# Optimization experiments

Measured on AMD Instinct MI355X. Metric: run time of the kernel, lower is better.

Reference implementation:

```python
"""Hybrid decoder layer: parallel token mixers (sliding-window GQA with sinks + chunked GLA) merged by per-channel sigmoid gates, followed by a causal ConvFFN, with adaLN conditioning on every sub-layer.

Inputs:  x (BATCH, SEQ, D_MODEL) float32, c (BATCH, D_MODEL) float32, plus parameters (per-layer ones stacked on a leading DEPTH axis; rel_bias_table is shared by all layers).
Output:  (BATCH, SEQ, D_MODEL).
"""
import math
import jax, jax.numpy as jnp
from jax import lax

D_MODEL = 2048
BATCH = 4
SEQ = 4096
DEPTH = 1

N_Q_HEADS = 16
N_KV_HEADS = 4
HEAD_DIM = 64
WINDOW = 128
ATTN_BLOCK = 128
N_BUCKETS = 32
MAX_DISTANCE = 128
GLA_HEADS = 4
GLA_DK = D_MODEL // 2 // GLA_HEADS
GLA_DV = D_MODEL // GLA_HEADS
GLA_LOWRANK = 16
GLA_NORMALIZER = 16.0
GLA_CHUNK = 64
D_FF = 5632
CONV_WIDTH = 3
EPS = 1e-6
NEG_INF = -1e30

ATTN_Q_W = N_Q_HEADS * HEAD_DIM
ATTN_KV_W = N_KV_HEADS * HEAD_DIM
GLA_K_W = GLA_HEADS * GLA_DK
GLA_V_W = GLA_HEADS * GLA_DV
IN_SPLITS = (ATTN_Q_W, ATTN_KV_W, ATTN_KV_W, GLA_K_W, GLA_K_W, GLA_V_W, GLA_V_W, GLA_LOWRANK, D_MODEL, D_MODEL)
D_IN = sum(IN_SPLITS)


def rms_norm(x, gain):
    xf = x.astype(jnp.float32)
    y = xf * lax.rsqrt(jnp.mean(xf * xf, axis=-1, keepdims=True) + EPS)
    return (y * gain.astype(jnp.float32)).astype(x.dtype)


def modulate(h, shift, scale):
    return h * (1 + scale[:, None, :]) + shift[:, None, :]


def t5_bucket(dist):
    """Unidirectional T5 bucket for dist = query_pos - key_pos >= 0."""
    max_exact = N_BUCKETS // 2
    d = jnp.maximum(dist, 0)
    large = max_exact + (jnp.log(jnp.maximum(d, 1).astype(jnp.float32) / max_exact)
                         / math.log(MAX_DISTANCE / max_exact) * (N_BUCKETS - max_exact)).astype(jnp.int32)
    large = jnp.minimum(large, N_BUCKETS - 1)
    return jnp.where(d < max_exact, d, large)


def sliding_window_attention(q, k, v, q_gain, k_gain, sinks, rel_bias_table):
    """q: (B,S,Hq,Dh); k, v: (B,S,Hkv,Dh) -> (B,S,Hq*Dh). Key t' visible to query t iff 0 <= t - t' < WINDOW."""
    B, S = q.shape[0], q.shape[1]
    nb = S // ATTN_BLOCK
    G = N_Q_HEADS // N_KV_HEADS
    f32 = jnp.float32
    q = rms_norm(q, q_gain)
    k = rms_norm(k, k_gain)
    qb = q.reshape(B, nb, ATTN_BLOCK, N_KV_HEADS, G, HEAD_DIM)

    def band(t):
        tb = t.reshape(B, nb, ATTN_BLOCK, N_KV_HEADS, HEAD_DIM)
        prev = jnp.pad(tb, ((0, 0), (1, 0), (0, 0), (0, 0), (0, 0)))[:, :-1]
        return jnp.concatenate([prev, tb], axis=2)

    kb, vb = band(k), band(v)
    scores = jnp.einsum('bnqhgd,bnkhd->bhgnqk', qb, kb, preferred_element_type=f32) * (HEAD_DIM ** -0.5)

    i = jnp.arange(ATTN_BLOCK)[:, None]
    j = jnp.arange(2 * ATTN_BLOCK)[None, :]
    dist = i + ATTN_BLOCK - j
    in_window = (dist >= 0) & (dist < WINDOW)
    first_block = (jnp.arange(nb) == 0)[:, None, None]
    valid = in_window[None] & ~(first_block & (j < ATTN_BLOCK)[None])

    bias = rel_bias_table[t5_bucket(dist)].astype(f32)
    bias = bias.transpose(2, 0, 1).reshape(N_KV_HEADS, G, 1, ATTN_BLOCK, 2 * ATTN_BLOCK)
    scores = jnp.where(valid, scores + bias, NEG_INF)

    sink = sinks.astype(f32).reshape(N_KV_HEADS, G, 1, 1, 1)
    m = jnp.maximum(jnp.max(scores, axis=-1, keepdims=True), sink)
    p = jnp.exp(scores - m)
    probs = p / (jnp.sum(p, axis=-1, keepdims=True) + jnp.exp(sink - m))
    out = jnp.einsum('bhgnqk,bnkhd->bnqhgd', probs.astype(vb.dtype), vb)
    return out.reshape(B, S, ATTN_Q_W).astype(q.dtype)


def gated_linear_attention(q, k, v, gk_log, out_gate, o_gain):
    """GLA: S_t = diag(alpha_t) S_{t-1} + k_t v_t^T, o_t = q_t S_t, chunked.
    q, k, gk_log: (B,S,H,dk); v, out_gate: (B,S,H,dv) -> (B,S,H*dv)."""
    B, S = q.shape[0], q.shape[1]
    nc = S // GLA_CHUNK
    C = GLA_CHUNK
    f32 = jnp.float32

    def chunk(t):
        return t.astype(f32).reshape(B, nc, C, GLA_HEADS, t.shape[-1]).transpose(0, 3, 1, 2, 4)

    qc = chunk(q) * (GLA_DK ** -0.5)
    kc = chunk(k)
    vc = chunk(v)
    g = jnp.cumsum(chunk(gk_log), axis=3)
    g_last = g[:, :, :, -1:, :]
    q_dec = qc * jnp.exp(g)
    k_inv = kc * jnp.exp(-g)
    k_to_end = kc * jnp.exp(g_last - g)

    causal = jnp.tril(jnp.ones((C, C), dtype=bool))
    A = jnp.where(causal, jnp.einsum('bhnid,bhnjd->bhnij', q_dec, k_inv), 0.0)
    o_intra = jnp.einsum('bhnij,bhnjv->bhniv', A, vc)

    def step(state, inp):
        qd, kte, vv, decay = inp
        o = jnp.einsum('bhcd,bhdv->bhcv', qd, state)
        state = decay[..., None] * state + jnp.einsum('bhcd,bhcv->bhdv', kte, vv)
        return state, o

    xs = (jnp.moveaxis(q_dec, 2, 0), jnp.moveaxis(k_to_end, 2, 0), jnp.moveaxis(vc, 2, 0),
          jnp.moveaxis(jnp.exp(g_last[:, :, :, 0, :]), 2, 0))
    state0 = jnp.zeros((B, GLA_HEADS, GLA_DK, GLA_DV), f32)
    _, o_inter = lax.scan(step, state0, xs)
    o = o_intra + jnp.moveaxis(o_inter, 0, 2)
    o = o.transpose(0, 2, 3, 1, 4).reshape(B, S, GLA_HEADS, GLA_DV)
    o = rms_norm(o, o_gain) * jax.nn.silu(out_gate.astype(f32))
    return o.reshape(B, S, GLA_V_W).astype(q.dtype)


def conv_ffn(h, w_up, conv_w, conv_b, w_down):
    """Up-projection -> causal depthwise conv (width 3) over positions -> SiLU-gated product -> down-projection."""
    S = h.shape[1]
    u = h @ w_up
    up = jnp.pad(u, ((0, 0), (CONV_WIDTH - 1, 0), (0, 0)))
    y = conv_b
    for tap in range(CONV_WIDTH):
        y = y + conv_w[tap] * up[:, tap:tap + S]
    a, b = jnp.split(y, 2, axis=-1)
    return (jax.nn.silu(a) * b) @ w_down


def setup_inputs(seed: int = 0) -> dict:
    key = jax.random.key(seed)
    ks = jax.random.split(key, 24)
    f32 = jnp.float32
    L, D = DEPTH, D_MODEL

    def nrm(k, shape, scale):
        return jax.random.normal(k, shape, f32) * scale

    return {
        "x": nrm(ks[0], (BATCH, SEQ, D), 1.0),
        "c": nrm(ks[1], (BATCH, D), 1.0),
        "rel_bias_table": nrm(ks[2], (N_BUCKETS, N_Q_HEADS), 0.5),
        "w_ada": nrm(ks[3], (L, D, 6 * D), D ** -0.5),
        "b_ada": nrm(ks[4], (L, 6 * D), 0.02),
        "norm1_gain": 1.0 + nrm(ks[5], (L, D), 0.02),
        "w_in": nrm(ks[6], (L, D, D_IN), D ** -0.5),
        "q_norm_gain": 1.0 + nrm(ks[7], (L, HEAD_DIM), 0.02),
        "k_norm_gain": 1.0 + nrm(ks[8], (L, HEAD_DIM), 0.02),
        "attn_sinks": nrm(ks[9], (L, N_Q_HEADS), 0.5),
        "w_gk_up": nrm(ks[10], (L, GLA_LOWRANK, GLA_K_W), GLA_LOWRANK ** -0.5),
        "b_gk": nrm(ks[11], (L, GLA_K_W), 0.02),
        "gla_norm_gain": 1.0 + nrm(ks[12], (L, GLA_DV), 0.02),
        "w_branch_attn": nrm(ks[13], (L, ATTN_Q_W, D), ATTN_Q_W ** -0.5),
        "w_branch_gla": nrm(ks[14], (L, GLA_V_W, D), GLA_V_W ** -0.5),
        "w_out": nrm(ks[15], (L, D, D), D ** -0.5),
        "norm2_gain": 1.0 + nrm(ks[16], (L, D), 0.02),
        "w_ffn_up": nrm(ks[17], (L, D, 2 * D_FF), D ** -0.5),
        "ffn_conv_w": nrm(ks[18], (L, CONV_WIDTH, 2 * D_FF), CONV_WIDTH ** -0.5),
        "ffn_conv_b": nrm(ks[19], (L, 2 * D_FF), 0.02),
        "w_ffn_down": nrm(ks[20], (L, D_FF, D), D_FF ** -0.5),
    }


def reference(x, c, rel_bias_table, w_ada, b_ada, norm1_gain, w_in, q_norm_gain, k_norm_gain,
              attn_sinks, w_gk_up, b_gk, gla_norm_gain, w_branch_attn, w_branch_gla, w_out,
              norm2_gain, w_ffn_up, ffn_conv_w, ffn_conv_b, w_ffn_down):
    B, S = x.shape[0], x.shape[1]
    offsets = []
    acc = 0
    for width in IN_SPLITS[:-1]:
        acc += width
        offsets.append(acc)
    c_act = jax.nn.silu(c)

    for l in range(DEPTH):
        mod = c_act @ w_ada[l] + b_ada[l]
        shift1, scale1, gate1, shift2, scale2, gate2 = jnp.split(mod, 6, axis=-1)

        h = modulate(rms_norm(x, norm1_gain[l]), shift1, scale1)
        proj = h @ w_in[l]
        aq, ak, av, gq, gk, gv, gr, glr, ga, gb = jnp.split(proj, offsets, axis=-1)

        y_attn = sliding_window_attention(
            aq.reshape(B, S, N_Q_HEADS, HEAD_DIM),
            ak.reshape(B, S, N_KV_HEADS, HEAD_DIM),
            av.reshape(B, S, N_KV_HEADS, HEAD_DIM),
            q_norm_gain[l], k_norm_gain[l], attn_sinks[l], rel_bias_table)

        gk_log = jax.nn.log_sigmoid((glr @ w_gk_up[l] + b_gk[l]).astype(jnp.float32)) / GLA_NORMALIZER
        y_gla = gated_linear_attention(
            gq.reshape(B, S, GLA_HEADS, GLA_DK),
            gk.reshape(B, S, GLA_HEADS, GLA_DK),
            gv.reshape(B, S, GLA_HEADS, GLA_DV),
            gk_log.reshape(B, S, GLA_HEADS, GLA_DK),
            gr.reshape(B, S, GLA_HEADS, GLA_DV),
            gla_norm_gain[l])

        merged = (jax.nn.sigmoid(ga) * (y_attn @ w_branch_attn[l])
                  + jax.nn.sigmoid(gb) * (y_gla @ w_branch_gla[l]))
        x = x + gate1[:, None, :] * (merged @ w_out[l])

        h2 = modulate(rms_norm(x, norm2_gain[l]), shift2, scale2)
        x = x + gate2[:, None, :] * conv_ffn(h2, w_ffn_up[l], ffn_conv_w[l], ffn_conv_b[l], w_ffn_down[l])
    return x
```

## Files before the change

kernel.hip:

```cpp
#include <hip/hip_runtime.h>
#include <hip/hip_cooperative_groups.h>
#include <cstdio>
#include <cstdint>
namespace cg = cooperative_groups;

namespace pg8 {
#define PG8_LAS __attribute__((address_space(3)))
typedef unsigned short bf16_t;
typedef short bf16x8 __attribute__((ext_vector_type(8)));
typedef float f32x4 __attribute__((ext_vector_type(4)));
typedef unsigned u32x4 __attribute__((ext_vector_type(4)));
constexpr int BM = 256, BK = 64, HALF = 128, HTB = HALF * BK * 2, STAGE_BYTES = 8 * HTB, NXCD = 8, WGM = 4;

__host__ __device__ __forceinline__ int lds_byte(int r, int c) { const int st = (r >> 4) * 2 + (c >> 5), rr = r & 15, cc = c & 31, ob = rr * 64 + cc * 2; return st * 1024 + (ob ^ (((ob >> 9) & 1) << 5)); }
__host__ __device__ __forceinline__ void stage_rc(int b, int& R, int& C) { const int st = b / 1024, sb = b % 1024, swz = sb ^ (((sb >> 9) & 1) << 5); R = (st >> 1) * 16 + swz / 64; C = (st & 1) * 32 + (swz % 64) / 2; }
__host__ __device__ __forceinline__ int perm32(int rho) { const int n = rho >> 4, i = rho & 15; return 8 * (i >> 2) + 4 * n + (i & 3); }

struct Unit { int pm, pn; };
struct Gemm { const bf16_t* A; const bf16_t* Bt; int M, N, K; };

struct StaticOrder {
    int nM, nN, nwg, G, c, wgm;
    __host__ __device__ void init(int M, int N, int G_, int c_, int wgm_ = WGM) { nM = M / BM; nN = N / BM; nwg = nM * nN; G = G_; c = c_; wgm = wgm_; }
    __host__ __device__ bool next(int i, Unit& u) const {
        const long L = (long)i * G + c; if (L >= nwg) return false;
        int wgid = (int)L; { const int q = nwg / NXCD, r = nwg % NXCD, xcd = wgid % NXCD, off = wgid / NXCD; wgid = (xcd < r ? xcd * (q + 1) : r * (q + 1) + (xcd - r) * q) + off; }
        const int nig = wgm * nN, gid = wgid / nig, fm = gid * wgm, gsz = (nM - fm) < wgm ? (nM - fm) : wgm;
        u.pm = fm + ((wgid % nig) % gsz); u.pn = (wgid % nig) / gsz; return true;
    }
};

__device__ __forceinline__ unsigned cvt_pk_bf16(float lo, float hi) { unsigned r; asm volatile("v_cvt_pk_bf16_f32 %0, %1, %2" : "=v"(r) : "v"(lo), "v"(hi)); return r; }

template <class Epi, class Sched, bool ALIGN_EPI = false, bool SP2 = false>
__device__ __forceinline__ void gemm_phase(PG8_LAS unsigned char* lds, const Gemm g, const Sched& S, const Epi& E) {
    const int tid = threadIdx.x, wid = __builtin_amdgcn_readfirstlane(tid >> 6), lane = tid & 63, wr = wid >> 2, wc = wid & 3, fr = lane & 15, fq = lane >> 4;
    const int K = g.K, nt = K / BK;
    unsigned voffA[2], voffB[2];
#pragma unroll
    for (int i = 0; i < 2; ++i) { int R, C; stage_rc(tid * 16 + i * 8192, R, C); const int Rb = 64 * (R >> 5) + (Epi::PERM ? perm32(R & 31) : (R & 31));
        const int Ra = Epi::ROWP ? ((R & 64) + 4 * (R & 15) + ((R >> 4) & 3)) : R;
        voffA[i] = (unsigned)(Ra * K + C) * 2u; voffB[i] = (unsigned)(Rb * K + C) * 2u; }
    const size_t kstep = (size_t)(BK * 2);
    const size_t hstep = (size_t)HALF * K * 2;
    const size_t hstepB = (size_t)32 * K * 2;
    const size_t tstep = (size_t)BM * K * 2;
    const unsigned ldsw = (unsigned)wid * 1024u;
    const int aoff = lds_byte(wr * 64 + fr, fq * 8), boff = lds_byte(wc * 32 + fr, fq * 8);
#define PG8_SA(b, h) (((b) * 2 + (h)) * HTB)
#define PG8_SB(b, h) ((4 + (b) * 2 + (h)) * HTB)
#define PG8_STAGE(bufoff, gbase, voff) do { _Pragma("unroll") for (int _i = 0; _i < 2; ++_i) \
        __builtin_amdgcn_global_load_lds((const unsigned*)((const char*)(gbase) + (voff)[_i]), (PG8_LAS unsigned*)(lds + (bufoff) + ldsw + _i * 8192), 16, 0, 0); } while (0)
#define PG8_LDA(dst, b, h) do { _Pragma("unroll") for (int m = 0; m < 4; ++m) _Pragma("unroll") for (int k = 0; k < 2; ++k) dst[m][k] = *(const PG8_LAS bf16x8*)(lds + PG8_SA(b, h) + aoff + m * 2048 + k * 1024); } while (0)
#define PG8_LDB(dst, b, h) do { _Pragma("unroll") for (int n = 0; n < 2; ++n) _Pragma("unroll") for (int k = 0; k < 2; ++k) dst[n][k] = *(const PG8_LAS bf16x8*)(lds + PG8_SB(b, h) + boff + n * 2048 + k * 1024); } while (0)
#define PG8_MMA(ai, bj, At, Bt) do { __builtin_amdgcn_s_setprio(1); _Pragma("unroll") for (int m = 0; m < 4; ++m) _Pragma("unroll") for (int n = 0; n < 2; ++n) _Pragma("unroll") for (int k = 0; k < 2; ++k) \
        acc[ai][bj][m][n] = __builtin_amdgcn_mfma_f32_16x16x32_bf16(Bt[n][k], At[m][k], acc[ai][bj][m][n], 0, 0, 0); __builtin_amdgcn_s_setprio(0); } while (0)
#define PG8_WAIT_V(n) asm volatile("s_waitcnt vmcnt(" #n ")" ::: "memory")
#define PG8_WAIT_L(n) asm volatile("s_waitcnt lgkmcnt(" #n ")" ::: "memory")
#define PG8_BAR __builtin_amdgcn_s_barrier()
#define PG8_SCHED __builtin_amdgcn_sched_barrier(0)
    Unit cur, nxt; int ui = 0;
    if (!S.next(0, cur)) return;
    f32x4 acc[2][2][4][2];
#pragma unroll
    for (int a = 0; a < 2; ++a)
#pragma unroll
        for (int b = 0; b < 2; ++b)
#pragma unroll
            for (int m = 0; m < 4; ++m)
#pragma unroll
                for (int n = 0; n < 2; ++n) acc[a][b][m][n] = (f32x4){0.f, 0.f, 0.f, 0.f};
    bf16x8 At[4][2], B0[2][2], B1[2][2];
    const char* cA = (const char*)g.A + (size_t)cur.pm * tstep; const char* cB = (const char*)g.Bt + (size_t)cur.pn * tstep;
    if constexpr (SP2) {
        PG8_STAGE(PG8_SB(0, 0), cB, voffB); PG8_STAGE(PG8_SB(0, 1), cB + hstepB, voffB); PG8_STAGE(PG8_SA(0, 0), cA, voffA); PG8_STAGE(PG8_SA(0, 1), cA + hstep, voffA);
        if (wr == 1) PG8_BAR;
        PG8_WAIT_V(2); PG8_BAR;
        PG8_STAGE(PG8_SB(1, 0), cB + kstep, voffB); PG8_STAGE(PG8_SA(1, 0), cA + kstep, voffA); PG8_STAGE(PG8_SB(1, 1), cB + hstepB + kstep, voffB);
        PG8_WAIT_V(6); PG8_BAR;
    } else {
        PG8_STAGE(PG8_SB(0, 0), cB, voffB); PG8_STAGE(PG8_SA(0, 0), cA, voffA); PG8_STAGE(PG8_SB(0, 1), cB + hstepB, voffB); PG8_STAGE(PG8_SA(0, 1), cA + hstep, voffA);
        if (wr == 1) PG8_BAR;
        PG8_WAIT_V(4); PG8_BAR;
        PG8_STAGE(PG8_SB(1, 0), cB + kstep, voffB); PG8_STAGE(PG8_SA(1, 0), cA + kstep, voffA); PG8_STAGE(PG8_SB(1, 1), cB + hstepB + kstep, voffB);
        PG8_WAIT_V(6); PG8_BAR;
    }
    for (;;) {
        const bool has_next = S.next(ui + 1, nxt);
        const char* nA = has_next ? (const char*)g.A + (size_t)nxt.pm * tstep : cA; const char* nB = has_next ? (const char*)g.Bt + (size_t)nxt.pn * tstep : cB;
        for (int t = 0; t < nt; t += 2) {
            const bool last = (t == nt - 2);
            const char* a1 = cA + (size_t)(t + 1) * kstep;
            const char* a2 = last ? nA : cA + (size_t)(t + 2) * kstep; const char* b2 = last ? nB : cB + (size_t)(t + 2) * kstep;
            const char* a3 = a2 + kstep; const char* b3 = b2 + kstep;
            if constexpr (SP2) {
            PG8_LDB(B0, 0, 0); PG8_LDB(B1, 0, 1); PG8_SCHED; PG8_LDA(At, 0, 0); PG8_STAGE(PG8_SA(1, 1), a1 + hstep, voffA);
            PG8_WAIT_V(8); PG8_WAIT_L(0); PG8_BAR; PG8_MMA(0, 0, At, B0); PG8_MMA(0, 1, At, B1); PG8_BAR; PG8_SCHED;
            PG8_LDA(At, 0, 1); PG8_STAGE(PG8_SB(0, 0), b2, voffB); PG8_STAGE(PG8_SB(0, 1), b2 + hstepB, voffB); PG8_STAGE(PG8_SA(0, 0), a2, voffA);
            PG8_WAIT_V(8); PG8_WAIT_L(0); PG8_BAR; PG8_MMA(1, 0, At, B0); PG8_MMA(1, 1, At, B1); PG8_BAR; PG8_SCHED;
            PG8_LDB(B0, 1, 0); PG8_LDB(B1, 1, 1); PG8_SCHED; PG8_LDA(At, 1, 0); PG8_STAGE(PG8_SA(0, 1), a2 + hstep, voffA);
            PG8_WAIT_V(8); PG8_WAIT_L(0); PG8_BAR; PG8_MMA(0, 0, At, B0); PG8_MMA(0, 1, At, B1); PG8_BAR; PG8_SCHED;
            PG8_LDA(At, 1, 1); PG8_STAGE(PG8_SB(1, 0), b3, voffB); PG8_STAGE(PG8_SB(1, 1), b3 + hstepB, voffB); PG8_STAGE(PG8_SA(1, 0), a3, voffA);
            PG8_WAIT_V(8); PG8_WAIT_L(0); PG8_BAR; PG8_MMA(1, 0, At, B0); PG8_MMA(1, 1, At, B1); PG8_BAR; PG8_SCHED;
            } else {
            PG8_LDB(B0, 0, 0); PG8_SCHED; PG8_LDA(At, 0, 0); PG8_STAGE(PG8_SA(1, 1), a1 + hstep, voffA);
            PG8_WAIT_L(8); PG8_BAR; PG8_WAIT_L(0); PG8_MMA(0, 0, At, B0); PG8_BAR; PG8_SCHED;
            PG8_LDB(B1, 0, 1); PG8_STAGE(PG8_SB(0, 0), b2, voffB);
            PG8_BAR; PG8_WAIT_L(0); PG8_MMA(0, 1, At, B1); PG8_BAR;
            PG8_LDA(At, 0, 1); PG8_STAGE(PG8_SA(0, 0), a2, voffA);
            PG8_BAR; PG8_WAIT_L(0); PG8_MMA(1, 0, At, B0); PG8_BAR; PG8_SCHED;
            PG8_STAGE(PG8_SB(0, 1), b2 + hstepB, voffB);
            PG8_WAIT_V(6); PG8_BAR; PG8_MMA(1, 1, At, B1); PG8_BAR;
            PG8_LDB(B0, 1, 0); PG8_SCHED; PG8_LDA(At, 1, 0); PG8_STAGE(PG8_SA(0, 1), a2 + hstep, voffA);
            PG8_WAIT_L(8); PG8_BAR; PG8_WAIT_L(0); PG8_MMA(0, 0, At, B0); PG8_BAR; PG8_SCHED;
            PG8_LDB(B1, 1, 1); PG8_STAGE(PG8_SB(1, 0), b3, voffB);
            PG8_BAR; PG8_WAIT_L(0); PG8_MMA(0, 1, At, B1); PG8_BAR;
            PG8_LDA(At, 1, 1); PG8_STAGE(PG8_SA(1, 0), a3, voffA);
            PG8_BAR; PG8_WAIT_L(0); PG8_MMA(1, 0, At, B0); PG8_BAR; PG8_SCHED;
            PG8_STAGE(PG8_SB(1, 1), b3 + hstepB, voffB);
            PG8_WAIT_V(6); PG8_BAR; PG8_MMA(1, 1, At, B1); PG8_BAR;
            }
        }
        if constexpr (ALIGN_EPI) { if (wr == 0) PG8_BAR; }
        E(acc, cur, wr, wc, fr, fq);
        if (!has_next) break;
#pragma unroll
        for (int a = 0; a < 2; ++a)
#pragma unroll
            for (int b = 0; b < 2; ++b)
#pragma unroll
                for (int m = 0; m < 4; ++m)
#pragma unroll
                    for (int n = 0; n < 2; ++n) acc[a][b][m][n] = (f32x4){0.f, 0.f, 0.f, 0.f};
        cur = nxt; cA = nA; cB = nB; ++ui;
        if constexpr (ALIGN_EPI) { if (wr == 1) PG8_BAR; }
    }
    PG8_WAIT_V(0);
    if constexpr (!ALIGN_EPI) { if (wr == 0) PG8_BAR; }
    PG8_BAR;
#undef PG8_SA
#undef PG8_SB
#undef PG8_STAGE
#undef PG8_LDA
#undef PG8_LDB
#undef PG8_MMA
#undef PG8_WAIT_V
#undef PG8_WAIT_L
#undef PG8_BAR
#undef PG8_SCHED
}
struct Gemm2 { const bf16_t* A0; const bf16_t* B0; int K0; const bf16_t* A1; const bf16_t* B1; int K1; };
template <class Epi, class Sched>
__device__ __forceinline__ void gemm_phase2(PG8_LAS unsigned char* lds, const Gemm2 g, const Sched& S, const Epi& E) {
    const int tid = threadIdx.x, wid = __builtin_amdgcn_readfirstlane(tid >> 6), lane = tid & 63, wr = wid >> 2, wc = wid & 3, fr = lane & 15, fq = lane >> 4;
    unsigned vA0[2], vB0[2], vA1[2], vB1[2];
#pragma unroll
    for (int i = 0; i < 2; ++i) { int R, C; stage_rc(tid * 16 + i * 8192, R, C); const int Rb = 64 * (R >> 5) + (Epi::PERM ? perm32(R & 31) : (R & 31));
        vA0[i] = (unsigned)(R * g.K0 + C) * 2u; vB0[i] = (unsigned)(Rb * g.K0 + C) * 2u; vA1[i] = (unsigned)(R * g.K1 + C) * 2u; vB1[i] = (unsigned)(Rb * g.K1 + C) * 2u; }
    const size_t kstep = (size_t)(BK * 2);
    const size_t hA0 = (size_t)HALF * g.K0 * 2, hB0 = (size_t)32 * g.K0 * 2, ts0 = (size_t)BM * g.K0 * 2;
    const size_t hA1 = (size_t)HALF * g.K1 * 2, hB1 = (size_t)32 * g.K1 * 2, ts1 = (size_t)BM * g.K1 * 2;
    const unsigned ldsw = (unsigned)wid * 1024u;
    const int aoff = lds_byte(wr * 64 + fr, fq * 8), boff = lds_byte(wc * 32 + fr, fq * 8);
#define PG8_SA(b, h) (((b) * 2 + (h)) * HTB)
#define PG8_SB(b, h) ((4 + (b) * 2 + (h)) * HTB)
#define PG8_STAGE(bufoff, gbase, voff) do { _Pragma("unroll") for (int _i = 0; _i < 2; ++_i) \
        __builtin_amdgcn_global_load_lds((const unsigned*)((const char*)(gbase) + (voff)[_i]), (PG8_LAS unsigned*)(lds + (bufoff) + ldsw + _i * 8192), 16, 0, 0); } while (0)
#define PG8_LDA(dst, b, h) do { _Pragma("unroll") for (int m = 0; m < 4; ++m) _Pragma("unroll") for (int k = 0; k < 2; ++k) dst[m][k] = *(const PG8_LAS bf16x8*)(lds + PG8_SA(b, h) + aoff + m * 2048 + k * 1024); } while (0)
#define PG8_LDB(dst, b, h) do { _Pragma("unroll") for (int n = 0; n < 2; ++n) _Pragma("unroll") for (int k = 0; k < 2; ++k) dst[n][k] = *(const PG8_LAS bf16x8*)(lds + PG8_SB(b, h) + boff + n * 2048 + k * 1024); } while (0)
#define PG8_MMA(ai, bj, At, Bt) do { __builtin_amdgcn_s_setprio(1); _Pragma("unroll") for (int m = 0; m < 4; ++m) _Pragma("unroll") for (int n = 0; n < 2; ++n) _Pragma("unroll") for (int k = 0; k < 2; ++k) \
        acc[ai][bj][m][n] = __builtin_amdgcn_mfma_f32_16x16x32_bf16(Bt[n][k], At[m][k], acc[ai][bj][m][n], 0, 0, 0); __builtin_amdgcn_s_setprio(0); } while (0)
#define PG8_WAIT_V(n) asm volatile("s_waitcnt vmcnt(" #n ")" ::: "memory")
#define PG8_WAIT_L(n) asm volatile("s_waitcnt lgkmcnt(" #n ")" ::: "memory")
#define PG8_BAR __builtin_amdgcn_s_barrier()
#define PG8_SCHED __builtin_amdgcn_sched_barrier(0)
    Unit cur, nxt; int ui = 0, seg = 0;
    if (!S.next(0, cur)) return;
    f32x4 acc[2][2][4][2];
#pragma unroll
    for (int a = 0; a < 2; ++a)
#pragma unroll
        for (int b = 0; b < 2; ++b)
#pragma unroll
            for (int m = 0; m < 4; ++m)
#pragma unroll
                for (int n = 0; n < 2; ++n) acc[a][b][m][n] = (f32x4){0.f, 0.f, 0.f, 0.f};
    bf16x8 At[4][2], B0[2][2], B1[2][2];
    const char* cA = (const char*)g.A0 + (size_t)cur.pm * ts0; const char* cB = (const char*)g.B0 + (size_t)cur.pn * ts0;
    unsigned cvA[2] = {vA0[0], vA0[1]}, cvB[2] = {vB0[0], vB0[1]}; size_t chA = hA0, chB = hB0; int nt = g.K0 / BK;
    PG8_STAGE(PG8_SB(0, 0), cB, cvB); PG8_STAGE(PG8_SB(0, 1), cB + chB, cvB); PG8_STAGE(PG8_SA(0, 0), cA, cvA); PG8_STAGE(PG8_SA(0, 1), cA + chA, cvA);
    if (wr == 1) PG8_BAR;
    PG8_WAIT_V(2); PG8_BAR;
    PG8_STAGE(PG8_SB(1, 0), cB + kstep, cvB); PG8_STAGE(PG8_SA(1, 0), cA + kstep, cvA); PG8_STAGE(PG8_SB(1, 1), cB + chB + kstep, cvB);
    PG8_WAIT_V(6); PG8_BAR;
    for (;;) {
        bool has_next = true; const char* nA; const char* nB; unsigned nvA[2], nvB[2]; size_t nhA, nhB; int nnt;
        if (seg == 0) { nA = (const char*)g.A1 + (size_t)cur.pm * ts1; nB = (const char*)g.B1 + (size_t)cur.pn * ts1; nvA[0] = vA1[0]; nvA[1] = vA1[1]; nvB[0] = vB1[0]; nvB[1] = vB1[1]; nhA = hA1; nhB = hB1; nnt = g.K1 / BK; }
        else { has_next = S.next(ui + 1, nxt);
            if (has_next) { nA = (const char*)g.A0 + (size_t)nxt.pm * ts0; nB = (const char*)g.B0 + (size_t)nxt.pn * ts0; nvA[0] = vA0[0]; nvA[1] = vA0[1]; nvB[0] = vB0[0]; nvB[1] = vB0[1]; nhA = hA0; nhB = hB0; nnt = g.K0 / BK; }
            else { nA = cA; nB = cB; nvA[0] = cvA[0]; nvA[1] = cvA[1]; nvB[0] = cvB[0]; nvB[1] = cvB[1]; nhA = chA; nhB = chB; nnt = nt; } }
        for (int t = 0; t < nt; t += 2) {
            const bool last = (t == nt - 2);
            const char* a1 = cA + (size_t)(t + 1) * kstep;
            const char* a2 = last ? nA : cA + (size_t)(t + 2) * kstep; const char* b2 = last ? nB : cB + (size_t)(t + 2) * kstep;
            const char* a3 = a2 + kstep; const char* b3 = b2 + kstep;
            unsigned xA[2], xB[2]; xA[0] = last ? nvA[0] : cvA[0]; xA[1] = last ? nvA[1] : cvA[1]; xB[0] = last ? nvB[0] : cvB[0]; xB[1] = last ? nvB[1] : cvB[1];
            const size_t xhA = last ? nhA : chA, xhB = last ? nhB : chB;
            PG8_LDB(B0, 0, 0); PG8_LDB(B1, 0, 1); PG8_SCHED; PG8_LDA(At, 0, 0); PG8_STAGE(PG8_SA(1, 1), a1 + chA, cvA);
            PG8_WAIT_V(8); PG8_WAIT_L(0); PG8_BAR; PG8_MMA(0, 0, At, B0); PG8_MMA(0, 1, At, B1); PG8_BAR; PG8_SCHED;
            PG8_LDA(At, 0, 1); PG8_STAGE(PG8_SB(0, 0), b2, xB); PG8_STAGE(PG8_SB(0, 1), b2 + xhB, xB); PG8_STAGE(PG8_SA(0, 0), a2, xA);
            PG8_WAIT_V(8); PG8_WAIT_L(0); PG8_BAR; PG8_MMA(1, 0, At, B0); PG8_MMA(1, 1, At, B1); PG8_BAR; PG8_SCHED;
            PG8_LDB(B0, 1, 0); PG8_LDB(B1, 1, 1); PG8_SCHED; PG8_LDA(At, 1, 0); PG8_STAGE(PG8_SA(0, 1), a2 + xhA, xA);
            PG8_WAIT_V(8); PG8_WAIT_L(0); PG8_BAR; PG8_MMA(0, 0, At, B0); PG8_MMA(0, 1, At, B1); PG8_BAR; PG8_SCHED;
            PG8_LDA(At, 1, 1); PG8_STAGE(PG8_SB(1, 0), b3, xB); PG8_STAGE(PG8_SB(1, 1), b3 + xhB, xB); PG8_STAGE(PG8_SA(1, 0), a3, xA);
            PG8_WAIT_V(8); PG8_WAIT_L(0); PG8_BAR; PG8_MMA(1, 0, At, B0); PG8_MMA(1, 1, At, B1); PG8_BAR; PG8_SCHED;
        }
        if (wr == 0) PG8_BAR;
        if (seg == 0) E.mid(acc, cur, wr, wc, fr, fq); else E(acc, cur, wr, wc, fr, fq);
        if (seg == 1 && !has_next) break;
        if (seg == 1) {
#pragma unroll
            for (int a = 0; a < 2; ++a)
#pragma unroll
                for (int b = 0; b < 2; ++b)
#pragma unroll
                    for (int m = 0; m < 4; ++m)
#pragma unroll
                        for (int n = 0; n < 2; ++n) acc[a][b][m][n] = (f32x4){0.f, 0.f, 0.f, 0.f};
            cur = nxt; ++ui; }
        seg ^= 1; cA = nA; cB = nB; cvA[0] = nvA[0]; cvA[1] = nvA[1]; cvB[0] = nvB[0]; cvB[1] = nvB[1]; chA = nhA; chB = nhB; nt = nnt;
        if (wr == 1) PG8_BAR;
    }
    PG8_WAIT_V(0);
    PG8_BAR;
#undef PG8_SA
#undef PG8_SB
#undef PG8_STAGE
#undef PG8_LDA
#undef PG8_LDB
#undef PG8_MMA
#undef PG8_WAIT_V
#undef PG8_WAIT_L
#undef PG8_BAR
#undef PG8_SCHED
}
}

#define P2_WGM 4
#define P7_WGM 4
#define P8_WGM 4
#define P10_WGM 8
#define P12_WGM 4
#ifndef PG8_SP2V
#define PG8_SP2V true
#endif
typedef unsigned short bf16;
typedef float f32x4 __attribute__((ext_vector_type(4)));
typedef unsigned u32x4 __attribute__((ext_vector_type(4)));
typedef unsigned u32x2 __attribute__((ext_vector_type(2)));
#define LAS __attribute__((address_space(3)))
constexpr int NWAVES = 8, NT_BLK = 512;
constexpr int DM = 2048, BATCH = 4, SEQ = 4096, M = BATCH * SEQ;
constexpr int D_IN = 11792, NIN_PAD = 12032;
constexpr int DFF = 5632, NUP = 2 * DFF;
constexpr int NMOD = 6 * DM;
constexpr float EPS = 1e-6f;
constexpr int ADA_KS = 32;

constexpr size_t MiB = 1u << 20;
constexpr size_t WS_MODP = 64 * 1024;
constexpr size_t WS_MODF = 0 * MiB + 65536;
constexpr size_t WS_WIN  = 2 * MiB;
constexpr size_t WS_YATT = 2 * MiB;
constexpr size_t WS_XN   = 49 * MiB;
constexpr size_t WS_O    = 182 * MiB;
constexpr size_t WS_AM = 34 * MiB, WS_DEC = 42 * MiB, WS_QD = 49 * MiB, WS_KTET = 81 * MiB;
constexpr size_t WS_WBA  = 113 * MiB, WS_WBG = 117 * MiB, WS_WOUT = 125 * MiB;
constexpr size_t WS_GLR  = 133 * MiB;
constexpr size_t WS_AQ = 134 * MiB, WS_AK = 166 * MiB, WS_AV = 174 * MiB, WS_GQ = 182 * MiB, WS_GK = 214 * MiB;
constexpr size_t WS_GV = 246 * MiB, WS_GR = 310 * MiB;
constexpr size_t WS_MODP2 = 502 * MiB;
constexpr size_t WS_M1   = 49 * MiB;
constexpr size_t WS_MRG  = 310 * MiB;
constexpr size_t WS_WUP  = 374 * MiB;
constexpr size_t WS_WDN  = 418 * MiB;
constexpr size_t WS_ACT  = 113 * MiB;
constexpr size_t WS_HALO = 290 * MiB;
constexpr size_t WS_X1B  = 440 * MiB;
constexpr size_t WS_END  = 512 * MiB;

constexpr int LDS_BYTES = 163840;

__device__ __forceinline__ float bf2f(unsigned v) { return __uint_as_float(v << 16); }
__device__ __forceinline__ unsigned f2bf(float f) { unsigned u = __float_as_uint(f); return (u + 0x7fffu + ((u >> 16) & 1u)) >> 16; }
typedef float f32x2_t __attribute__((ext_vector_type(2))); typedef __bf16 bf16x2_t __attribute__((ext_vector_type(2)));
__device__ __forceinline__ unsigned pk2(float lo, float hi) { f32x2_t v = {lo, hi}; bf16x2_t b = __builtin_convertvector(v, bf16x2_t); return __builtin_bit_cast(unsigned, b); }
__device__ __forceinline__ float sigmoidf_(float x) { return __builtin_amdgcn_rcpf(1.f + __builtin_amdgcn_exp2f(-1.4426950408889634f * x)); }
__device__ __forceinline__ float wave_sum(float v) {
#pragma unroll
    for (int o = 1; o < 64; o <<= 1) v += __shfl_xor(v, o);
    return v;
}
__device__ __forceinline__ void unpack8(const u32x4 w, float (&f)[8]) {
    f[0] = bf2f(w.x & 0xffffu); f[1] = bf2f(w.x >> 16); f[2] = bf2f(w.y & 0xffffu); f[3] = bf2f(w.y >> 16);
    f[4] = bf2f(w.z & 0xffffu); f[5] = bf2f(w.z >> 16); f[6] = bf2f(w.w & 0xffffu); f[7] = bf2f(w.w >> 16);
}

__device__ __forceinline__ void unpack8u(const u32x2 w, float (&f)[8]) {
    const float k = 1.0f / 255.0f;
    f[0] = (float)(w.x & 0xffu) * k; f[1] = (float)((w.x >> 8) & 0xffu) * k; f[2] = (float)((w.x >> 16) & 0xffu) * k; f[3] = (float)(w.x >> 24) * k;
    f[4] = (float)(w.y & 0xffu) * k; f[5] = (float)((w.y >> 8) & 0xffu) * k; f[6] = (float)((w.y >> 16) & 0xffu) * k; f[7] = (float)(w.y >> 24) * k;
}
using pg8::Unit;
struct EpiInProj {
    static constexpr bool PERM = true; static constexpr bool ROWP = false;
    bf16 *AQ, *AK, *AV, *GQ, *GK, *GV, *GR; unsigned char *GA, *GB; float* GLR; const float *qg, *kg;
    __device__ __forceinline__ void operator()(const f32x4 (&acc)[2][2][4][2], const Unit& u, int wr, int wc, int fr, int fq) const {
        const int pn = u.pn; const int rowb = u.pm * 256 + wr * 64 + fr; const int cw = 64 * wc + 8 * fq;
        if (pn < 5) {
            bf16* dst; int ld; const float* gain; float sc;
            if (pn < 4) { dst = AQ + pn * 256; ld = 1024; gain = qg; sc = 0.125f; } else { dst = AK; ld = 256; gain = kg; sc = 1.f; }
            f32x4 g[2][2];
#pragma unroll
            for (int bj = 0; bj < 2; ++bj)
#pragma unroll
                for (int n = 0; n < 2; ++n) g[bj][n] = *(const f32x4*)(gain + 32 * bj + 8 * fq + 4 * n) * sc;
#pragma unroll
            for (int ai = 0; ai < 2; ++ai)
#pragma unroll
                for (int m = 0; m < 4; ++m) {
                    float ss = 0.f;
#pragma unroll
                    for (int bj = 0; bj < 2; ++bj)
#pragma unroll
                        for (int n = 0; n < 2; ++n) { const f32x4 v = acc[ai][bj][m][n]; ss += (v[0] * v[0] + v[1] * v[1]) + (v[2] * v[2] + v[3] * v[3]); }
                    ss += __shfl_xor(ss, 16); ss += __shfl_xor(ss, 32);
                    const float r = 1.0f / sqrtf(ss * (1.f / 64.f) + EPS);
                    bf16* rowp = dst + (size_t)(rowb + ai * 128 + m * 16) * ld + cw;
#pragma unroll
                    for (int bj = 0; bj < 2; ++bj) { const f32x4 v0 = acc[ai][bj][m][0] * r * g[bj][0], v1 = acc[ai][bj][m][1] * r * g[bj][1];
                        u32x4 w; w.x = pk2(v0[0], v0[1]); w.y = pk2(v0[2], v0[3]); w.z = pk2(v1[0], v1[1]); w.w = pk2(v1[2], v1[3]);
                        *(u32x4*)(rowp + 32 * bj) = w; }
                }
        } else if (pn == 46) {
            if (wc == 0 && fq < 2) {
#pragma unroll
                for (int ai = 0; ai < 2; ++ai)
#pragma unroll
                    for (int m = 0; m < 4; ++m) { float* rowp = GLR + (size_t)(rowb + ai * 128 + m * 16) * 16 + 8 * fq;
                        *(f32x4*)(rowp) = acc[ai][0][m][0]; *(f32x4*)(rowp + 4) = acc[ai][0][m][1]; }
            }
        } else {
            bf16* dst; int ld; int act;
            if (pn == 5)       { dst = AV; ld = 256; act = 0; }
            else if (pn < 10)  { dst = GQ + (pn - 6) * 256;  ld = 1024; act = 1; }
            else if (pn < 14)  { dst = GK + (pn - 10) * 256; ld = 1024; act = 0; }
            else if (pn < 22)  { dst = GV + (pn - 14) * 256; ld = 2048; act = 0; }
            else if (pn < 30)  { dst = GR + (pn - 22) * 256; ld = 2048; act = 2; }
            else {
                unsigned char* d8 = (pn < 38) ? GA + (pn - 30) * 256 : GB + (pn - 38) * 256;
#pragma unroll
                for (int ai = 0; ai < 2; ++ai)
#pragma unroll
                    for (int m = 0; m < 4; ++m) { unsigned char* rowp = d8 + (size_t)(rowb + ai * 128 + m * 16) * 2048 + cw;
#pragma unroll
                        for (int bj = 0; bj < 2; ++bj) { unsigned q[8];
#pragma unroll
                            for (int e = 0; e < 4; ++e) { q[e] = (unsigned)fmaxf(1.0f, rintf(255.0f * sigmoidf_(acc[ai][bj][m][0][e]))); q[4 + e] = (unsigned)fmaxf(1.0f, rintf(255.0f * sigmoidf_(acc[ai][bj][m][1][e]))); }
                            u32x2 w; w.x = q[0] | (q[1] << 8) | (q[2] << 16) | (q[3] << 24); w.y = q[4] | (q[5] << 8) | (q[6] << 16) | (q[7] << 24);
                            *(u32x2*)(rowp + 32 * bj) = w; } }
                return; }
#pragma unroll
            for (int ai = 0; ai < 2; ++ai)
#pragma unroll
                for (int m = 0; m < 4; ++m) { bf16* rowp = dst + (size_t)(rowb + ai * 128 + m * 16) * ld + cw;
#pragma unroll
                    for (int bj = 0; bj < 2; ++bj) { f32x4 v0 = acc[ai][bj][m][0], v1 = acc[ai][bj][m][1];
                        if (act == 1) { v0 = v0 * 0.0625f; v1 = v1 * 0.0625f; }
                        else if (act >= 2) {
#pragma unroll
                            for (int e = 0; e < 4; ++e) { const float s0 = sigmoidf_(v0[e]), s1 = sigmoidf_(v1[e]); v0[e] = (act == 2) ? v0[e] * s0 : s0; v1[e] = (act == 2) ? v1[e] * s1 : s1; } }
                        u32x4 w; w.x = pk2(v0[0], v0[1]); w.y = pk2(v0[2], v0[3]); w.z = pk2(v1[0], v1[1]); w.w = pk2(v1[2], v1[3]);
                        *(u32x4*)(rowp + 32 * bj) = w; } }
        }
    }
};
template <int MODE  > struct EpiBf16Gate {
    static constexpr bool PERM = true; static constexpr bool ROWP = false;
    bf16* O; int ldc; const bf16* G; const bf16* ADD;
    __device__ __forceinline__ void operator()(const f32x4 (&acc)[2][2][4][2], const Unit& u, int wr, int wc, int fr, int fq) const {
        const int rowb = u.pm * 256 + wr * 64 + fr; const int col0 = u.pn * 256 + 64 * wc + 8 * fq;
#pragma unroll
        for (int ai = 0; ai < 2; ++ai)
#pragma unroll
            for (int m = 0; m < 4; ++m) { const size_t ro = (size_t)(rowb + ai * 128 + m * 16) * ldc + col0;
#pragma unroll
                for (int bj = 0; bj < 2; ++bj) { float v[8];
#pragma unroll
                    for (int e = 0; e < 4; ++e) { v[e] = acc[ai][bj][m][0][e]; v[4 + e] = acc[ai][bj][m][1][e]; }
                    if (MODE >= 1) { float gg[8]; unpack8(*(const u32x4*)(G + ro + 32 * bj), gg);
#pragma unroll
                        for (int e = 0; e < 8; ++e) v[e] *= gg[e]; }
                    if (MODE == 2) { float aa[8]; unpack8(*(const u32x4*)(ADD + ro + 32 * bj), aa);
#pragma unroll
                        for (int e = 0; e < 8; ++e) v[e] += aa[e]; }
                    u32x4 w; w.x = pk2(v[0], v[1]); w.y = pk2(v[2], v[3]); w.z = pk2(v[4], v[5]); w.w = pk2(v[6], v[7]);
                    *(u32x4*)(O + ro + 32 * bj) = w; } }
    }
};
struct EpiRes {
    static constexpr bool PERM = false; static constexpr bool ROWP = false;
    const float* base; float* out; const float* gate; int row_base;
    __device__ __forceinline__ void operator()(const f32x4 (&acc)[2][2][4][2], const Unit& u, int wr, int wc, int fr, int fq) const {
        const int rowb = u.pm * 256 + wr * 64 + fr; const int col0 = u.pn * 256 + 64 * wc + 4 * fq;
        const int b = (row_base + u.pm * 256) >> 12;
        f32x4 gv[2][2];
#pragma unroll
        for (int bj = 0; bj < 2; ++bj)
#pragma unroll
            for (int n = 0; n < 2; ++n) gv[bj][n] = *(const f32x4*)(gate + (size_t)b * NMOD + col0 + 32 * bj + 16 * n);
#pragma unroll
        for (int ai = 0; ai < 2; ++ai)
#pragma unroll
            for (int m = 0; m < 4; ++m) { const size_t ro = (size_t)(rowb + ai * 128 + m * 16) * DM + col0;
#pragma unroll
                for (int bj = 0; bj < 2; ++bj)
#pragma unroll
                    for (int n = 0; n < 2; ++n) { const f32x4 bs = *(const f32x4*)(base + ro + 32 * bj + 16 * n);
                        *(f32x4*)(out + ro + 32 * bj + 16 * n) = bs + gv[bj][n] * acc[ai][bj][m][n]; } }
    }
};

struct EpiResToBf16 {
    static constexpr bool PERM = true; static constexpr bool ROWP = false;
    const float* base; bf16* out; const float* gate;
    __device__ __forceinline__ void operator()(const f32x4 (&acc)[2][2][4][2], const Unit& u, int wr, int wc, int fr, int fq) const {
        const int rowb = u.pm * 256 + wr * 64 + fr; const int col0 = u.pn * 256 + 64 * wc + 8 * fq;
        const int b = (u.pm * 256) >> 12;
        f32x4 gv[2][2];
#pragma unroll
        for (int bj = 0; bj < 2; ++bj)
#pragma unroll
            for (int n = 0; n < 2; ++n) gv[bj][n] = *(const f32x4*)(gate + (size_t)b * NMOD + col0 + 32 * bj + 4 * n);
#pragma unroll
        for (int ai = 0; ai < 2; ++ai)
#pragma unroll
            for (int m = 0; m < 4; ++m) { const size_t ro = (size_t)(rowb + ai * 128 + m * 16) * DM + col0;
#pragma unroll
                for (int bj = 0; bj < 2; ++bj) { const f32x4 b0 = *(const f32x4*)(base + ro + 32 * bj), b1 = *(const f32x4*)(base + ro + 32 * bj + 4);
                    const f32x4 v0 = b0 + gv[bj][0] * acc[ai][bj][m][0], v1 = b1 + gv[bj][1] * acc[ai][bj][m][1];
                    u32x4 w; w.x = pk2(v0[0], v0[1]); w.y = pk2(v0[2], v0[3]); w.z = pk2(v1[0], v1[1]); w.w = pk2(v1[2], v1[3]);
                    *(u32x4*)(out + ro + 32 * bj) = w; } }
    }
};
struct EpiResFromBf16 {
    static constexpr bool PERM = false; static constexpr bool ROWP = false;
    const bf16* base; float* out; const float* gate;
    __device__ __forceinline__ void operator()(const f32x4 (&acc)[2][2][4][2], const Unit& u, int wr, int wc, int fr, int fq) const {
        const int rowb = u.pm * 256 + wr * 64 + fr; const int col0 = u.pn * 256 + 64 * wc + 4 * fq;
        const int b = (u.pm * 256) >> 12;
        f32x4 gv[2][2];
#pragma unroll
        for (int bj = 0; bj < 2; ++bj)
#pragma unroll
            for (int n = 0; n < 2; ++n) gv[bj][n] = *(const f32x4*)(gate + (size_t)b * NMOD + col0 + 32 * bj + 16 * n);
#pragma unroll
        for (int ai = 0; ai < 2; ++ai)
#pragma unroll
            for (int m = 0; m < 4; ++m) { const size_t ro = (size_t)(rowb + ai * 128 + m * 16) * DM + col0;
#pragma unroll
                for (int bj = 0; bj < 2; ++bj)
#pragma unroll
                    for (int n = 0; n < 2; ++n) { const u32x2 bw = *(const u32x2*)(base + ro + 32 * bj + 16 * n);
                        const f32x4 bs = (f32x4){bf2f(bw.x & 0xffffu), bf2f(bw.x >> 16), bf2f(bw.y & 0xffffu), bf2f(bw.y >> 16)};
                        *(f32x4*)(out + ro + 32 * bj + 16 * n) = bs + gv[bj][n] * acc[ai][bj][m][n]; } }
    }
};
__device__ __forceinline__ f32x4 dpp_shr1(f32x4 old, f32x4 v) { f32x4 r;
#pragma unroll
    for (int e = 0; e < 4; ++e) r[e] = __int_as_float(__builtin_amdgcn_update_dpp(__float_as_int(old[e]), __float_as_int(v[e]), 0x111, 0xf, 0xf, false)); return r; }
struct EpiConvGate {
    static constexpr bool PERM = true; static constexpr bool ROWP = true;
    bf16* ACT; float* HALO; const float* cw; const float* cb; LAS float* xch;
    __device__ __forceinline__ void operator()(const f32x4 (&acc)[2][2][4][2], const Unit& u, int wr, int wc, int fr, int fq) const {
        const int pm = u.pm, pn = u.pn;
        if (fr == 15) {
#pragma unroll
            for (int ai = 0; ai < 2; ++ai)
#pragma unroll
                for (int bj = 0; bj < 2; ++bj)
#pragma unroll
                    for (int n = 0; n < 2; ++n) { LAS float* d = xch + (((ai * 2 + wr) * 4 + wc) * 2) * 64 + 32 * bj + 8 * fq + 4 * n;
                        *(LAS f32x4*)(d) = acc[ai][bj][2][n]; *(LAS f32x4*)(d + 64) = acc[ai][bj][3][n]; }
        }
        { const int colh = pn * 256 + 64 * wc + 8 * fq;
          if (wr == 0 && fr == 0) {
#pragma unroll
            for (int bj = 0; bj < 2; ++bj)
#pragma unroll
                for (int n = 0; n < 2; ++n) { *(f32x4*)(HALO + (size_t)(pm * 4 + 0) * NUP + colh + 32 * bj + 4 * n) = acc[0][bj][0][n]; *(f32x4*)(HALO + (size_t)(pm * 4 + 1) * NUP + colh + 32 * bj + 4 * n) = acc[0][bj][1][n]; }
          }
          if (wr == 1 && fr == 15) {
#pragma unroll
            for (int bj = 0; bj < 2; ++bj)
#pragma unroll
                for (int n = 0; n < 2; ++n) { *(f32x4*)(HALO + (size_t)(pm * 4 + 2) * NUP + colh + 32 * bj + 4 * n) = acc[1][bj][2][n]; *(f32x4*)(HALO + (size_t)(pm * 4 + 3) * NUP + colh + 32 * bj + 4 * n) = acc[1][bj][3][n]; }
          } }
        asm volatile("s_waitcnt lgkmcnt(0)" ::: "memory"); __builtin_amdgcn_s_barrier(); asm volatile("" ::: "memory");
#pragma unroll
        for (int n = 0; n < 2; ++n) {
            const int j0 = 128 * pn + 32 * wc + 8 * fq + 4 * n;
            f32x4 wa[3], wb[3];
#pragma unroll
            for (int tap = 0; tap < 3; ++tap) { wa[tap] = *(const f32x4*)(cw + (size_t)tap * NUP + j0); wb[tap] = *(const f32x4*)(cw + (size_t)tap * NUP + DFF + j0); }
            const f32x4 ba = *(const f32x4*)(cb + j0), bb = *(const f32x4*)(cb + DFF + j0);
#pragma unroll
            for (int ai = 0; ai < 2; ++ai) {
                f32x4 a62 = (f32x4){0.f, 0.f, 0.f, 0.f}, a63 = a62, b62 = a62, b63 = a62;
                if (wr == 1 || ai == 1) {
                    const int sai = (wr == 1) ? ai : ai - 1, swr = 1 - wr;
                    const LAS float* src = xch + (((sai * 2 + swr) * 4 + wc) * 2) * 64 + 8 * fq + 4 * n;
                    a62 = *(const LAS f32x4*)(src); a63 = *(const LAS f32x4*)(src + 64); b62 = *(const LAS f32x4*)(src + 32); b63 = *(const LAS f32x4*)(src + 96);
                }
                const f32x4 ua0 = acc[ai][0][0][n], ua1 = acc[ai][0][1][n], ua2 = acc[ai][0][2][n], ua3 = acc[ai][0][3][n];
                const f32x4 ub0 = acc[ai][1][0][n], ub1 = acc[ai][1][1][n], ub2 = acc[ai][1][2][n], ub3 = acc[ai][1][3][n];
                const f32x4 sa3 = dpp_shr1(a63, ua3), sa2 = dpp_shr1(a62, ua2), sb3 = dpp_shr1(b63, ub3), sb2 = dpp_shr1(b62, ub2);
                f32x4 ya[4], yb[4];
                ya[0] = ba + wa[2] * ua0 + wa[1] * sa3 + wa[0] * sa2; yb[0] = bb + wb[2] * ub0 + wb[1] * sb3 + wb[0] * sb2;
                ya[1] = ba + wa[2] * ua1 + wa[1] * ua0 + wa[0] * sa3; yb[1] = bb + wb[2] * ub1 + wb[1] * ub0 + wb[0] * sb3;
                ya[2] = ba + wa[2] * ua2 + wa[1] * ua1 + wa[0] * ua0; yb[2] = bb + wb[2] * ub2 + wb[1] * ub1 + wb[0] * ub0;
                ya[3] = ba + wa[2] * ua3 + wa[1] * ua2 + wa[0] * ua1; yb[3] = bb + wb[2] * ub3 + wb[1] * ub2 + wb[0] * ub1;
#pragma unroll
                for (int m = 0; m < 4; ++m) {
                    f32x4 r;
#pragma unroll
                    for (int e = 0; e < 4; ++e) r[e] = ya[m][e] * sigmoidf_(ya[m][e]) * yb[m][e];
                    const bool skip = (ai == 0) && (wr == 0) && (m < 2) && (fr == 0);
                    if (!skip) { u32x2 w; w.x = pk2(r[0], r[1]); w.y = pk2(r[2], r[3]);
                        *(u32x2*)(ACT + (size_t)(pm * 256 + ai * 128 + wr * 64 + 4 * fr + m) * DFF + j0) = w; }
                }
            }
        }
    }
};

struct EpiMerge {
    static constexpr bool PERM = true; static constexpr bool ROWP = false;
    bf16* O; const unsigned char* GA; const unsigned char* GB;
    __device__ __forceinline__ void mid(f32x4 (&acc)[2][2][4][2], const Unit& u, int wr, int wc, int fr, int fq) const {
        const int rowb = u.pm * 256 + wr * 64 + fr; const int col0 = u.pn * 256 + 64 * wc + 8 * fq;
#pragma unroll
        for (int ai = 0; ai < 2; ++ai)
#pragma unroll
            for (int m = 0; m < 4; ++m) { const size_t ro = (size_t)(rowb + ai * 128 + m * 16) * DM + col0;
#pragma unroll
                for (int bj = 0; bj < 2; ++bj) { float ga[8], gb[8]; unpack8u(*(const u32x2*)(GA + ro + 32 * bj), ga); unpack8u(*(const u32x2*)(GB + ro + 32 * bj), gb);
#pragma unroll
                    for (int e = 0; e < 4; ++e) { acc[ai][bj][m][0][e] *= ga[e] * __builtin_amdgcn_rcpf(gb[e]); acc[ai][bj][m][1][e] *= ga[4 + e] * __builtin_amdgcn_rcpf(gb[4 + e]); } } }
    }
    __device__ __forceinline__ void operator()(const f32x4 (&acc)[2][2][4][2], const Unit& u, int wr, int wc, int fr, int fq) const {
        const int rowb = u.pm * 256 + wr * 64 + fr; const int col0 = u.pn * 256 + 64 * wc + 8 * fq;
#pragma unroll
        for (int ai = 0; ai < 2; ++ai)
#pragma unroll
            for (int m = 0; m < 4; ++m) { const size_t ro = (size_t)(rowb + ai * 128 + m * 16) * DM + col0;
#pragma unroll
                for (int bj = 0; bj < 2; ++bj) { float gb[8]; unpack8u(*(const u32x2*)(GB + ro + 32 * bj), gb); float v[8];
#pragma unroll
                    for (int e = 0; e < 4; ++e) { v[e] = acc[ai][bj][m][0][e] * gb[e]; v[4 + e] = acc[ai][bj][m][1][e] * gb[4 + e]; }
                    u32x4 w; w.x = pk2(v[0], v[1]); w.y = pk2(v[2], v[3]); w.z = pk2(v[4], v[5]); w.w = pk2(v[6], v[7]);
                    *(u32x4*)(O + ro + 32 * bj) = w; } }
    }
};
template <int MAP  > __device__ __forceinline__ int dst_row(int n) {
    if (MAP == 1) { return n < 7680 ? n : (n < 7696 ? n + 4096 : n - 16); }
    if (MAP == 2) { const int half = n >= DFF ? 1 : 0, j = n - half * DFF; return 256 * (j >> 7) + 64 * ((j >> 5) & 3) + 32 * half + (j & 31); }
    return n;
}
template <int MAP> __device__ __forceinline__ void transpose_item(const float* W, int K, int N, bf16* WT, LAS float* scr, int item, int lane) {
    const int nblk = (N + 31) / 32, kb = item / nblk, nb = item % nblk, k0 = 64 * kb, n0 = 32 * nb;
    const int nn = n0 + (lane & 31); const bool ok = nn < N;
    float v[32];
    const float* wp = W + (size_t)(k0 + (lane >> 5)) * N + nn;
#pragma unroll
    for (int i = 0; i < 32; ++i) v[i] = ok ? wp[(size_t)(2 * i) * N] : 0.f;
#pragma unroll
    for (int i = 0; i < 32; ++i) scr[(2 * i + (lane >> 5)) * 33 + (lane & 31)] = v[i];
    asm volatile("s_waitcnt lgkmcnt(0)" ::: "memory");
    const int c = lane & 7;
#pragma unroll
    for (int j = 0; j < 4; ++j) { const int n = (lane >> 3) + 8 * j; const LAS float* s = scr + (8 * c) * 33 + n;
        u32x4 o; o.x = pk2(s[0 * 33], s[1 * 33]); o.y = pk2(s[2 * 33], s[3 * 33]); o.z = pk2(s[4 * 33], s[5 * 33]); o.w = pk2(s[6 * 33], s[7 * 33]);
        if (n0 + n < N) *(u32x4*)(WT + (size_t)dst_row<MAP>(n0 + n) * K + k0 + 8 * c) = o; }
    asm volatile("s_waitcnt lgkmcnt(0)" ::: "memory");
}

#define GAS __attribute__((address_space(1)))
#define XB_TMO      128
#define XB_XCNT(j)  (256  + 64 * (j))
#define XB_XSUB(j)  (1280 + 64 * (j))
#define XB_XGEN(j)  (2304 + 64 * (j))
#define XB_TOP      3328
#define XB_TOPGEN   3392
#define XCD_BAR_WORDS 3456
#define XB_SPIN_CAP (1u << 18)
__device__ __forceinline__ unsigned xb_ld(unsigned* p)              { return __hip_atomic_load(p, __ATOMIC_RELAXED, __HIP_MEMORY_SCOPE_AGENT); }
__device__ __forceinline__ unsigned xb_add(unsigned* p, unsigned v) { return __hip_atomic_fetch_add(p, v, __ATOMIC_RELAXED, __HIP_MEMORY_SCOPE_AGENT); }
__device__ __forceinline__ unsigned xb_xcc_id() { return (unsigned)__builtin_amdgcn_s_getreg((3 << 11) | 20) & 0xFu; }
#define XB_SPIN(cond, bar) do { unsigned _sp = 0; while (cond) { __builtin_amdgcn_s_sleep(1); \
    if ((++_sp & 255u) == 0u) { if (xb_ld(&(bar)[XB_TMO])) break; if (_sp > XB_SPIN_CAP) { atomicAdd(&(bar)[XB_TMO], 1u); break; } } } } while (0)
struct XcdBarrier { unsigned* bar; unsigned x; volatile LAS unsigned* st; };
__device__ __forceinline__ XcdBarrier xcd_barrier_post(unsigned* bar, volatile LAS unsigned* st) {
    XcdBarrier b; b.bar = bar; b.x = xb_xcc_id(); b.st = st;
    if (threadIdx.x == 0) (void)xb_add(&bar[XB_XCNT(b.x)], 1u);
    return b;
}
__device__ __forceinline__ void xcd_barrier_complete(unsigned* bar, unsigned x, unsigned& nloc, unsigned& nx) {
    const unsigned G = gridDim.x * gridDim.y * gridDim.z;
    unsigned sum, cnt, mine, sp = 0u;
    for (;;) {
        sum = 0u; cnt = 0u; mine = 0u;
#pragma unroll
        for (unsigned j = 0; j < 16; ++j) { const unsigned c = xb_ld(&bar[XB_XCNT(j)]); sum += c; cnt += (c > 0u) ? 1u : 0u; mine = (j == x) ? c : mine; }
        if (sum == G) break;
        __builtin_amdgcn_s_sleep(1);
        if ((++sp & 255u) == 0u) { if (xb_ld(&bar[XB_TMO])) break; if (sp > XB_SPIN_CAP) { atomicAdd(&bar[XB_TMO], 1u); break; } }
    }
    nloc = mine > 0u ? mine : 1u; nx = cnt > 0u ? cnt : 1u;
}
__device__ __forceinline__ void xcd_barrier(const XcdBarrier& b) {
    asm volatile("s_waitcnt vmcnt(0)" ::: "memory");
    __syncthreads();
    if (threadIdx.x == 0) {
        unsigned* bar = b.bar;
        __builtin_amdgcn_s_waitcnt(0);
        unsigned nloc = b.st[0], nx = b.st[1];
        if (nloc == 0u) { xcd_barrier_complete(bar, b.x, nloc, nx); b.st[0] = nloc; b.st[1] = nx; }
        const unsigned old = xb_add(&bar[XB_XSUB(b.x)], 1u);
        const unsigned gen = old / nloc;
        if (old + 1u == (gen + 1u) * nloc) {
            __builtin_amdgcn_fence(__ATOMIC_RELEASE, "agent");
            asm volatile("s_waitcnt vmcnt(0)" ::: "memory");
            const unsigned og = xb_add(&bar[XB_TOP], 1u);
            const unsigned tg = og / nx;
            if (og + 1u == (tg + 1u) * nx) xb_add(&bar[XB_TOPGEN], 1u);
            else XB_SPIN(xb_ld(&bar[XB_TOPGEN]) == tg, bar);
            __builtin_amdgcn_fence(__ATOMIC_ACQUIRE, "agent");
            xb_add(&bar[XB_XGEN(b.x)], 1u);
            asm volatile("s_waitcnt vmcnt(0)" ::: "memory");
        } else {
            XB_SPIN(xb_ld(&bar[XB_XGEN(b.x)]) == gen, bar);
            __builtin_amdgcn_fence(__ATOMIC_ACQUIRE, "agent");
            asm volatile("s_waitcnt vmcnt(0)" ::: "memory");
        }
    }
    __syncthreads();
}

struct Args {
    const float* in[21]; float* out; unsigned char* ws; int ph_lo, ph_hi;
};

__global__ void __launch_bounds__(NT_BLK, 2) fwd_kernel(Args a) {
    extern __shared__ __attribute__((aligned(16))) unsigned char lds_raw[];
    LAS unsigned char* lds = (LAS unsigned char*)lds_raw;
    volatile LAS unsigned* bst = (volatile LAS unsigned*)((LAS unsigned char*)lds_raw + (LDS_BYTES - 16));
    if (threadIdx.x < 2) bst[threadIdx.x] = 0u;
    __syncthreads();
    XcdBarrier xbar = xcd_barrier_post((unsigned*)a.ws, bst);
    const int tid = threadIdx.x, lane = tid & 63, wave = __builtin_amdgcn_readfirstlane(tid >> 6);
    const int G = gridDim.x, bx = blockIdx.x;
    const int gw = bx * NWAVES + wave, NGW = G * NWAVES;
    unsigned char* ws = a.ws;
    const float* x = a.in[0]; const float* cvec = a.in[1]; const float* relb = a.in[2]; const float* w_ada = a.in[3]; const float* b_ada = a.in[4];
    const float* g1 = a.in[5]; const float* w_in = a.in[6]; const float* qg = a.in[7]; const float* kg = a.in[8]; const float* sinks = a.in[9];
    const float* wgk = a.in[10]; const float* bgk = a.in[11]; const float* glag = a.in[12]; const float* wba = a.in[13]; const float* wbg = a.in[14];
    const float* wout = a.in[15]; const float* g2 = a.in[16]; const float* wup = a.in[17]; const float* convw = a.in[18]; const float* convb = a.in[19]; const float* wdn = a.in[20];
    float* out = a.out;
    float* MODP = (float*)(ws + WS_MODP2); float* MODF = (float*)(ws + WS_MODF);
    bf16* WIN_T = (bf16*)(ws + WS_WIN); bf16* WBA_T = (bf16*)(ws + WS_WBA); bf16* WBG_T = (bf16*)(ws + WS_WBG); bf16* WOUT_T = (bf16*)(ws + WS_WOUT);
    bf16* WUP_T = (bf16*)(ws + WS_WUP); bf16* WDN_T = (bf16*)(ws + WS_WDN);
    bf16* XN = (bf16*)(ws + WS_XN); bf16* OB = (bf16*)(ws + WS_O); bf16* YATT = (bf16*)(ws + WS_YATT);
    float* GLR = (float*)(ws + WS_GLR);
    bf16* AMg = (bf16*)(ws + WS_AM); float* DECg = (float*)(ws + WS_DEC); bf16* QDg = (bf16*)(ws + WS_QD); bf16* KTETg = (bf16*)(ws + WS_KTET);
    bf16* AQ = (bf16*)(ws + WS_AQ); bf16* AK = (bf16*)(ws + WS_AK); bf16* AV = (bf16*)(ws + WS_AV); bf16* GQ = (bf16*)(ws + WS_GQ); bf16* GK = (bf16*)(ws + WS_GK);
    bf16* GV = (bf16*)(ws + WS_GV); bf16* GR = (bf16*)(ws + WS_GR); unsigned char* GA = (unsigned char*)out; unsigned char* GB = GA + (size_t)M * DM;
    bf16* X1B = (bf16*)(ws + WS_X1B); bf16* M1 = (bf16*)(ws + WS_M1); bf16* MRG = (bf16*)(ws + WS_MRG); bf16* ACT = (bf16*)(ws + WS_ACT); float* HALO = (float*)(ws + WS_HALO);
    const int lo = a.ph_lo, hi = a.ph_hi;
#ifndef DUP_MASK
#define DUP_MASK 0x0u
#endif
#define REP(k) _Pragma("unroll") for (int rep_ = 0; rep_ <= (int)((DUP_MASK >> (k)) & 1u); ++rep_)
#ifndef PH_MASK
#define PH_MASK 0xFFFFFFFFu
#endif
#define IN(k) (lo <= (k) && (k) < hi && ((PH_MASK >> (k)) & 1u))
#define SEAM(k) do { if (IN(k) && IN((k) + 1)) xcd_barrier(xbar); } while (0)

    if (IN(0)) REP(0) {
        for (int item = gw; item < ADA_KS * 48; item += NGW) {
            const int ks = item / 48, ng = item % 48, n0 = ng * 256 + lane * 4, k0 = ks * 64;
            f32x4 ac[4] = {{0.f, 0.f, 0.f, 0.f}, {0.f, 0.f, 0.f, 0.f}, {0.f, 0.f, 0.f, 0.f}, {0.f, 0.f, 0.f, 0.f}};
#pragma unroll 8
            for (int kk = 0; kk < 64; ++kk) { const int k = k0 + kk; const f32x4 w = *(const f32x4*)(w_ada + (size_t)k * NMOD + n0);
#pragma unroll
                for (int b = 0; b < 4; ++b) { const float cv = cvec[b * DM + k]; const float cs = cv * sigmoidf_(cv); ac[b] += w * cs; } }
#pragma unroll
            for (int b = 0; b < 4; ++b) *(f32x4*)(MODP + ((size_t)(ks * 4 + b)) * NMOD + n0) = ac[b];
        }
        LAS float* scr = (LAS float*)(lds + wave * 16384);
        constexpr int I_IN = 32 * 369, I_BA = 16 * 64, I_BG = 32 * 64, I_OUT = 32 * 64, I_DN = 88 * 64;
        for (int it = gw; it < I_IN + I_BA + I_BG + I_OUT + I_DN; it += NGW) {
            int r = it;
            if (r < I_IN) { transpose_item<1>(w_in, DM, D_IN, WIN_T, scr, r, lane); continue; } r -= I_IN;
            if (r < I_BA) { transpose_item<0>(wba, 1024, DM, WBA_T, scr, r, lane); continue; } r -= I_BA;
            if (r < I_BG) { transpose_item<0>(wbg, DM, DM, WBG_T, scr, r, lane); continue; } r -= I_BG;
            if (r < I_OUT) { transpose_item<0>(wout, DM, DM, WOUT_T, scr, r, lane); continue; } r -= I_OUT;
            transpose_item<0>(wdn, DFF, DM, WDN_T, scr, r, lane);
        }
        for (int i = bx * NT_BLK + tid; i < 240 * 256; i += G * NT_BLK) ((u32x4*)(WIN_T + (size_t)11792 * DM))[i] = (u32x4){0u, 0u, 0u, 0u};
    }
    SEAM(0);

    if (IN(1)) REP(1) {
        { const int per = (4 * NMOD) / G; for (int i = tid; i < per; i += NT_BLK) { const int idx = bx * per + i; const int b = idx / NMOD, n = idx % NMOD; float s = b_ada[n];
#pragma unroll
            for (int ks = 0; ks < ADA_KS; ++ks) s += MODP[((size_t)(ks * 4 + b)) * NMOD + n];
            MODF[idx] = s; } }
        LAS float* sA = (LAS float*)lds; LAS float* sB = sA + DM;
        const int rows_per = M / G; const int b = (bx * rows_per) >> 12;
        for (int k = 4 * tid; k < DM; k += 4 * NT_BLK) { f32x4 sh = *(const f32x4*)(b_ada + k), sc = *(const f32x4*)(b_ada + DM + k);
#pragma unroll 16
            for (int ks = 0; ks < ADA_KS; ++ks) { sh += *(const f32x4*)(MODP + ((size_t)(ks * 4 + b)) * NMOD + k); sc += *(const f32x4*)(MODP + ((size_t)(ks * 4 + b)) * NMOD + DM + k); }
            *(LAS f32x4*)(sA + k) = *(const f32x4*)(g1 + k) * (1.f + sc); *(LAS f32x4*)(sB + k) = sh; }
        __syncthreads();
        for (int r = wave; r < rows_per; r += 2 * NWAVES) {
            const size_t row0 = (size_t)bx * rows_per + r, row1 = row0 + NWAVES;
            const f32x4* xr0 = (const f32x4*)(x + row0 * DM) + lane; const f32x4* xr1 = (const f32x4*)(x + row1 * DM) + lane; f32x4 v0[8], v1[8];
#pragma unroll
            for (int j = 0; j < 8; ++j) { v0[j] = xr0[64 * j]; v1[j] = xr1[64 * j]; }
            float ss0 = 0.f, ss1 = 0.f;
#pragma unroll
            for (int j = 0; j < 8; ++j) { ss0 += (v0[j][0] * v0[j][0] + v0[j][1] * v0[j][1]) + (v0[j][2] * v0[j][2] + v0[j][3] * v0[j][3]);
                                          ss1 += (v1[j][0] * v1[j][0] + v1[j][1] * v1[j][1]) + (v1[j][2] * v1[j][2] + v1[j][3] * v1[j][3]); }
            const float rstd0 = 1.0f / sqrtf(wave_sum(ss0) * (1.f / DM) + EPS), rstd1 = 1.0f / sqrtf(wave_sum(ss1) * (1.f / DM) + EPS);
            u32x2* o80 = (u32x2*)(XN + row0 * DM) + lane; u32x2* o81 = (u32x2*)(XN + row1 * DM) + lane;
#pragma unroll
            for (int j = 0; j < 8; ++j) { const int k = 4 * lane + 256 * j; const f32x4 A4 = *(const LAS f32x4*)(sA + k), B4 = *(const LAS f32x4*)(sB + k);
                const f32x4 h0 = v0[j] * rstd0 * A4 + B4, h1 = v1[j] * rstd1 * A4 + B4;
                u32x2 w0, w1; w0.x = pk2(h0[0], h0[1]); w0.y = pk2(h0[2], h0[3]); w1.x = pk2(h1[0], h1[1]); w1.y = pk2(h1[2], h1[3]); o80[64 * j] = w0; o81[64 * j] = w1; }
        }
        __syncthreads();
    }
    SEAM(1);

    if (IN(2)) REP(2) {
        pg8::Gemm g{XN, WIN_T, M, NIN_PAD, DM}; pg8::StaticOrder S; S.init(M, NIN_PAD, G, bx, P2_WGM);
        EpiInProj E{AQ, AK, AV, GQ, GK, GV, GR, GA, GB, GLR, qg, kg};
        { const int nlong = ((M / 256) * (NIN_PAD / 256)) % G; const int nshort = G - nlong;
          if (nlong > 0 && bx >= nlong) { LAS float* scr = (LAS float*)(lds + wave * 16384); constexpr int I_UP = 32 * 352;
              for (int it = (bx - nlong) * NWAVES + wave; it < I_UP; it += nshort * NWAVES) transpose_item<2>(wup, DM, NUP, WUP_T, scr, it, lane); }
          else if (nlong == 0) { LAS float* scr = (LAS float*)(lds + wave * 16384); constexpr int I_UP = 32 * 352;
              for (int it = gw; it < I_UP; it += NGW) transpose_item<2>(wup, DM, NUP, WUP_T, scr, it, lane); } }
            __syncthreads();
        pg8::gemm_phase<EpiInProj, pg8::StaticOrder, true, PG8_SP2V>(lds, g, S, E);
    }
    SEAM(2);

    if (IN(3)) REP(3) {
        typedef short bf16x8 __attribute__((ext_vector_type(8)));
        LAS bf16* Ks = (LAS bf16*)lds;
        LAS bf16* VT = Ks + 256 * 72;
        LAS float* blut = (LAS float*)(VT + 64 * 264);
        const int l15 = lane & 15, l4 = lane >> 4;
        REP(13) for (int unit = bx; unit < 512; unit += G) {
            const int nb = unit & 31, hk = (unit >> 5) & 3, b = unit >> 7;
            const long tokb = (long)b * SEQ + nb * 128 - 128;
            const int gq = wave >> 1, hq = 4 * hk + gq; const float sink = sinks[hq];
            bf16x8 qf[4][2];
#pragma unroll
            for (int i = 0; i < 4; ++i) { const size_t tq = (size_t)b * SEQ + nb * 128 + 64 * (wave & 1) + 16 * i + l15;
                qf[i][0] = *(const bf16x8*)(AQ + tq * 1024 + hq * 64 + 8 * l4); qf[i][1] = *(const bf16x8*)(AQ + tq * 1024 + hq * 64 + 32 + 8 * l4); }
            __syncthreads();
#pragma unroll
            for (int i = 0; i < 4; ++i) { const int p = tid + 512 * i, key = p >> 3, ch = p & 7; const bool ok = (nb > 0) || (key >= 128);
                u32x4 kv = (u32x4){0u, 0u, 0u, 0u}, vv = (u32x4){0u, 0u, 0u, 0u};
                if (ok) { kv = *(const u32x4*)(AK + (size_t)(tokb + key) * 256 + hk * 64 + ch * 8); vv = *(const u32x4*)(AV + (size_t)(tokb + key) * 256 + hk * 64 + ch * 8); }
                *(LAS u32x4*)(Ks + key * 72 + ch * 8) = kv;
                LAS bf16* vt = VT + (ch * 8) * 264 + key;
                vt[0 * 264] = (bf16)(vv.x & 0xffffu); vt[1 * 264] = (bf16)(vv.x >> 16); vt[2 * 264] = (bf16)(vv.y & 0xffffu); vt[3 * 264] = (bf16)(vv.y >> 16);
                vt[4 * 264] = (bf16)(vv.z & 0xffffu); vt[5 * 264] = (bf16)(vv.z >> 16); vt[6 * 264] = (bf16)(vv.w & 0xffffu); vt[7 * 264] = (bf16)(vv.w >> 16); }
            { const int gq = tid >> 7, d = tid & 127; int bk;
              if (d < 16) bk = d; else { const float v = logf((float)d / 16.0f) / 2.0794415416798357f * 16.0f; bk = 16 + (int)v; if (bk > 31) bk = 31; }
              blut[tid] = relb[bk * 16 + 4 * hk + gq]; }
            __syncthreads();
            f32x4 bv[9];
#pragma unroll
            for (int t = 0; t < 9; ++t)
#pragma unroll
                for (int r = 0; r < 4; ++r) { const int dist = l15 - 4 * l4 - r + 128 - 16 * t; bv[t][r] = (dist >= 0 && dist < 128) ? blut[gq * 128 + (dist & 127)] : -1e30f; }
#pragma unroll 1
            for (int i = 0; i < 4; ++i) {
                const int q0 = 64 * (wave & 1) + 16 * i, kt0 = q0 >> 4, iq = q0 + l15;
                const size_t tokq = (size_t)b * SEQ + nb * 128 + iq;
                const bf16x8 qf0 = qf[0][0], qf1 = qf[0][1];
                qf[0][0] = qf[1][0]; qf[0][1] = qf[1][1]; qf[1][0] = qf[2][0]; qf[1][1] = qf[2][1]; qf[2][0] = qf[3][0]; qf[2][1] = qf[3][1];
                f32x4 sc[9];
#pragma unroll
                for (int t = 0; t < 9; ++t) { const LAS bf16* kp = Ks + (16 * (kt0 + t) + l15) * 72 + 8 * l4;
                    const bf16x8 a0 = *(const LAS bf16x8*)kp, a1 = *(const LAS bf16x8*)(kp + 32);
                    f32x4 z = (f32x4){0.f, 0.f, 0.f, 0.f};
                    z = __builtin_amdgcn_mfma_f32_16x16x32_bf16(a0, qf0, z, 0, 0, 0); sc[t] = __builtin_amdgcn_mfma_f32_16x16x32_bf16(a1, qf1, z, 0, 0, 0); }
                float mx = sink;
#pragma unroll
                for (int t = 0; t < 9; ++t) { const float pen = (nb == 0 && kt0 + t < 8) ? -1e30f : 0.f;
#pragma unroll
                    for (int r = 0; r < 4; ++r) { const float s = sc[t][r] + bv[t][r] + pen; sc[t][r] = s; mx = fmaxf(mx, s); } }
                mx = fmaxf(mx, __shfl_xor(mx, 16)); mx = fmaxf(mx, __shfl_xor(mx, 32));
                float sum = 0.f;
#pragma unroll
                for (int t = 0; t < 9; ++t)
#pragma unroll
                    for (int r = 0; r < 4; ++r) { const float p = __expf(sc[t][r] - mx); sc[t][r] = p; sum += p; }
                sum += __shfl_xor(sum, 16); sum += __shfl_xor(sum, 32);
                const float inv = 1.0f / (sum + __expf(sink - mx));
                f32x4 o[4];
#pragma unroll
                for (int dt = 0; dt < 4; ++dt) o[dt] = (f32x4){0.f, 0.f, 0.f, 0.f};
#pragma unroll
                for (int ks = 0; ks < 5; ++ks) { const int ta = 2 * ks, tb = (2 * ks + 1 < 9) ? 2 * ks + 1 : 2 * ks;
                    u32x4 pw; pw.x = pk2(sc[ta][0], sc[ta][1]); pw.y = pk2(sc[ta][2], sc[ta][3]);
                    if (2 * ks + 1 < 9) { pw.z = pk2(sc[tb][0], sc[tb][1]); pw.w = pk2(sc[tb][2], sc[tb][3]); } else { pw.z = 0u; pw.w = 0u; }
                    const bf16x8 pop = __builtin_bit_cast(bf16x8, pw);
#pragma unroll
                    for (int dt = 0; dt < 4; ++dt) { const LAS bf16* vp = VT + (16 * dt + l15) * 264 + 4 * l4;
                        const u32x2 va = *(const LAS u32x2*)(vp + 16 * (kt0 + ta)), vb = *(const LAS u32x2*)(vp + 16 * (kt0 + tb));
                        const u32x4 vw = (u32x4){va.x, va.y, vb.x, vb.y};
                        o[dt] = __builtin_amdgcn_mfma_f32_16x16x32_bf16(__builtin_bit_cast(bf16x8, vw), pop, o[dt], 0, 0, 0); } }
                bf16* op = YATT + tokq * 1024 + hq * 64 + 4 * l4;
#pragma unroll
                for (int dt = 0; dt < 4; ++dt) { u32x2 w; w.x = pk2(o[dt][0] * inv, o[dt][1] * inv); w.y = pk2(o[dt][2] * inv, o[dt][3] * inv); *(u32x2*)(op + 16 * dt) = w; }
            }
        }
        __syncthreads();
        {
            typedef short bf16x8 __attribute__((ext_vector_type(8)));
            LAS float* glrs = (LAS float*)lds;
            LAS float* tots = glrs + 1024;
            LAS float* Gs = tots + 512 + 256;
            LAS bf16* QDs = (LAS bf16*)(Gs + 64 * 256);
            LAS bf16* KIs = QDs + 64 * 264;
            const int dk = tid & 255, half = tid >> 8, l15 = lane & 15, l4 = lane >> 4, cg8 = (tid & 31) * 8, r0 = tid >> 5;
            REP(14) for (int u = bx; u < 1024; u += G) {
                const int pair = u >> 6, n = u & 63, b = pair >> 2, h = pair & 3; const size_t tokc = (size_t)b * SEQ + n * 64;
                __syncthreads();
                u32x4 q8[4], k8[4];
#pragma unroll
                for (int i = 0; i < 4; ++i) { const size_t go = (tokc + r0 + 16 * i) * 1024 + h * 256 + cg8; q8[i] = *(const u32x4*)(GQ + go); k8[i] = *(const u32x4*)(GK + go); }
                glrs[tid] = GLR[tokc * 16 + tid]; glrs[tid + 512] = GLR[tokc * 16 + 512 + tid];
                float wg[16];
#pragma unroll
                for (int r = 0; r < 16; ++r) wg[r] = wgk[r * 1024 + h * 256 + dk];
                const float bg = bgk[h * 256 + dk];
                __syncthreads();
                float gl[32]; float run = 0.f;
#pragma unroll
                for (int i = 0; i < 32; ++i) { const LAS f32x4* gp = (const LAS f32x4*)(glrs + (half * 32 + i) * 16); float z = bg;
#pragma unroll
                    for (int r4 = 0; r4 < 4; ++r4) { const f32x4 gg = gp[r4]; z += gg[0] * wg[4 * r4] + gg[1] * wg[4 * r4 + 1] + gg[2] * wg[4 * r4 + 2] + gg[3] * wg[4 * r4 + 3]; }
                    const float ls = fminf(z, 0.f) - __logf(1.0f + __expf(-fabsf(z))); run += ls * 0.0625f; gl[i] = run; }
                tots[half * 256 + dk] = run;
                __syncthreads();
                const float t0 = tots[dk], t1 = tots[256 + dk]; const float glast = t0 + t1, off = half ? t0 : 0.f;
#pragma unroll
                for (int i = 0; i < 32; ++i) Gs[(half * 32 + i) * 256 + dk] = gl[i] + off;
                const float eglast = __expf(glast);
                if (half == 0) DECg[(size_t)u * 256 + dk] = eglast;
                __syncthreads();
#pragma unroll
                for (int i = 0; i < 4; ++i) { const int row = r0 + 16 * i; const f32x4 ga = *(const LAS f32x4*)(Gs + row * 256 + cg8), gb = *(const LAS f32x4*)(Gs + row * 256 + cg8 + 4);
                    float qf[8], kf[8]; unpack8(q8[i], qf); unpack8(k8[i], kf); float qd[8], ki[8];
#pragma unroll
                    for (int e = 0; e < 4; ++e) { qd[e] = qf[e] * __expf(ga[e]); ki[e] = kf[e] * __expf(-ga[e]); qd[4 + e] = qf[4 + e] * __expf(gb[e]); ki[4 + e] = kf[4 + e] * __expf(-gb[e]); }
                    u32x4 qw, kw; qw.x = pk2(qd[0], qd[1]); qw.y = pk2(qd[2], qd[3]); qw.z = pk2(qd[4], qd[5]); qw.w = pk2(qd[6], qd[7]);
                    kw.x = pk2(ki[0], ki[1]); kw.y = pk2(ki[2], ki[3]); kw.z = pk2(ki[4], ki[5]); kw.w = pk2(ki[6], ki[7]);
                    *(LAS u32x4*)(QDs + row * 264 + cg8) = qw; *(LAS u32x4*)(KIs + row * 264 + cg8) = kw;
                    *(u32x4*)(QDg + ((size_t)u * 64 + row) * 256 + cg8) = qw; }
                __syncthreads();
                {
                    unsigned ktp[16];
#pragma unroll
                    for (int i = 0; i < 32; ++i) { const float kte = bf2f(KIs[(half * 32 + i) * 264 + dk]) * eglast;
                        if (i & 1) ktp[i >> 1] |= f2bf(kte) << 16; else ktp[i >> 1] = f2bf(kte); }
                    bf16* ktdst = KTETg + (size_t)u * 16384 + (size_t)((dk >> 5) * 8 + 4 * half) * 256 + (dk & 31) * 8;
#pragma unroll
                    for (int j = 0; j < 4; ++j) *(u32x4*)(ktdst + 256 * j) = (u32x4){ktp[4 * j], ktp[4 * j + 1], ktp[4 * j + 2], ktp[4 * j + 3]};
                }
                const int ti = wave >> 1;
#pragma unroll
                for (int tjj = 0; tjj < 2; ++tjj) { const int tj = 2 * (wave & 1) + tjj; f32x4 acc = (f32x4){0.f, 0.f, 0.f, 0.f};
                    if (tj <= ti) {
#pragma unroll
                        for (int s8 = 0; s8 < 8; ++s8) { const bf16x8 aop = *(const LAS bf16x8*)(KIs + (16 * tj + l15) * 264 + 32 * s8 + 8 * l4), bop = *(const LAS bf16x8*)(QDs + (16 * ti + l15) * 264 + 32 * s8 + 8 * l4);
                            acc = __builtin_amdgcn_mfma_f32_16x16x32_bf16(aop, bop, acc, 0, 0, 0); } }
                    const int ii = 16 * ti + l15, j0 = 16 * tj + 4 * l4;
                    u32x2 w; w.x = pk2(j0 <= ii ? acc[0] : 0.f, j0 + 1 <= ii ? acc[1] : 0.f); w.y = pk2(j0 + 2 <= ii ? acc[2] : 0.f, j0 + 3 <= ii ? acc[3] : 0.f);
                    *(u32x2*)(AMg + ((size_t)u * 64 + ii) * 64 + j0) = w; }
            }
            __syncthreads();
        }
    }
    SEAM(3);

    if (IN(4)) REP(4) {
        typedef short bf16x8 __attribute__((ext_vector_type(8)));
        typedef float f32x16 __attribute__((ext_vector_type(16)));
        LAS bf16* QDb = (LAS bf16*)lds;
        LAS bf16* AMs = QDb + 3 * 64 * 256;
        LAS bf16* VTs = AMs + 2 * 64 * 72;
        LAS bf16* SbT = VTs + 2 * 32 * 72;
        LAS float* DECs = (LAS float*)(SbT + 2 * 32 * 264);
        const int l15 = lane & 15, l4 = lane >> 4, l31 = lane & 31, l5 = lane >> 5;
        unsigned qsrc[4];
#pragma unroll
        for (int j = 0; j < 4; ++j) { const int r = 8 * wave + 2 * j + (lane >> 5); qsrc[j] = (unsigned)(r * 256 + (((lane & 31) ^ (r & 15)) * 8)) * 2u; }
        const unsigned qdst0 = (unsigned)(uintptr_t)QDb + (unsigned)wave * 4096u;
        for (int task = bx; task < 256; task += G) {
            const int pair = (task & 7) * 2 + ((task >> 3) >> 4), slice = (task >> 3) & 15;
            const int b = pair >> 2, h = pair & 3; const size_t u0 = (size_t)pair * 64;
            __syncthreads();
            for (int i = tid; i < 1056; i += NT_BLK) ((LAS u32x4*)SbT)[i] = (u32x4){0u, 0u, 0u, 0u};
            int qcur = 0;
#define G2_GLDS(gsrc, ldsdst) do { unsigned keep_; asm volatile("s_mov_b32 %0, m0\n\ts_mov_b32 m0, %2\n\ts_nop 0\n\tglobal_load_lds_dwordx4 %1, off\n\ts_mov_b32 m0, %0" : "=&s"(keep_) : "v"(gsrc), "s"(ldsdst) : "memory"); } while (0)
#define G2_DMA_Q(nn, buf) do { const char* qb_ = (const char*)(QDg + (u0 + (nn)) * 16384); const unsigned d_ = (unsigned)__builtin_amdgcn_readfirstlane((int)(qdst0 + (unsigned)(buf) * 32768u)); \
            _Pragma("unroll") for (int j_ = 0; j_ < 4; ++j_) G2_GLDS(qb_ + qsrc[j_], d_ + (unsigned)j_ * 1024u); } while (0)
#define G2_DMA_NEXT(n) do { const int nq_ = ((n) + 2 < 64) ? (n) + 2 : (n); const int qn_ = qcur ? qcur - 1 : 2; G2_DMA_Q(nq_, qn_); } while (0)
            if (wave < 4) {
                const int ti = wave;
                u32x4 ra0A, ra1A, rvA; float rdA;
                u32x4 ra0B, ra1B, rvB; float rdB;
#define G2_LOADO(nn, ra0, ra1, rv, rd) do { const size_t u_ = u0 + (nn); const size_t tokc_ = (size_t)b * SEQ + (size_t)(nn) * 64; \
                ra0 = *(const u32x4*)(AMg + u_ * 4096 + (size_t)tid * 8); ra1 = *(const u32x4*)(AMg + u_ * 4096 + (size_t)(tid + 256) * 8); \
                rv = *(const u32x4*)(GV + (tokc_ + (tid >> 2)) * 2048 + h * 512 + slice * 32 + (tid & 3) * 8); rd = DECg[u_ * 256 + tid]; } while (0)
#define G2_STEP_O(n, par, ra0, ra1, rv, rd) do { \
                    LAS bf16* AMn = AMs + (par) * 64 * 72; LAS bf16* VTn = VTs + (par) * 32 * 72; LAS float* DECn = DECs + (par) * 256; \
                    asm volatile("s_waitcnt vmcnt(10)" ::: "memory");       \
                    *(LAS u32x4*)(AMn + (tid >> 3) * 72 + (tid & 7) * 8) = ra0; *(LAS u32x4*)(AMn + ((tid >> 3) + 32) * 72 + (tid & 7) * 8) = ra1; \
                    { LAS bf16* vt = VTn + ((tid & 3) * 8) * 72 + (tid >> 2); \
                      vt[0 * 72] = (bf16)(rv.x & 0xffffu); vt[1 * 72] = (bf16)(rv.x >> 16); vt[2 * 72] = (bf16)(rv.y & 0xffffu); vt[3 * 72] = (bf16)(rv.y >> 16); \
                      vt[4 * 72] = (bf16)(rv.z & 0xffffu); vt[5 * 72] = (bf16)(rv.z >> 16); vt[6 * 72] = (bf16)(rv.w & 0xffffu); vt[7 * 72] = (bf16)(rv.w >> 16); \
                      DECn[tid] = rd; } \
                    __syncthreads(); \
                    G2_DMA_NEXT(n); \
                    { const int nl_ = ((n) + 2 < 64) ? (n) + 2 : (n); G2_LOADO(nl_, ra0, ra1, rv, rd); } \
                    { const LAS bf16* Sb = SbT + (par) * 32 * 264; const LAS bf16* Qb = QDb + qcur * 16384; \
                      f32x4 acc0 = (f32x4){0.f, 0.f, 0.f, 0.f}, acc1 = acc0; \
                      _Pragma("unroll") for (int s8 = 0; s8 < 8; ++s8) { const bf16x8 bop = *(const LAS bf16x8*)(Qb + (16 * ti + l15) * 256 + (((4 * s8 + l4) ^ l15) * 8)); \
                          const bf16x8 aop0 = *(const LAS bf16x8*)(Sb + l15 * 264 + 32 * s8 + 8 * l4), aop1 = *(const LAS bf16x8*)(Sb + (16 + l15) * 264 + 32 * s8 + 8 * l4); \
                          acc0 = __builtin_amdgcn_mfma_f32_16x16x32_bf16(aop0, bop, acc0, 0, 0, 0); acc1 = __builtin_amdgcn_mfma_f32_16x16x32_bf16(aop1, bop, acc1, 0, 0, 0); } \
                      _Pragma("unroll") for (int s2 = 0; s2 < 2; ++s2) { const bf16x8 bop = *(const LAS bf16x8*)(AMn + (16 * ti + l15) * 72 + 32 * s2 + 8 * l4); \
                          const bf16x8 aop0 = *(const LAS bf16x8*)(VTn + l15 * 72 + 32 * s2 + 8 * l4), aop1 = *(const LAS bf16x8*)(VTn + (16 + l15) * 72 + 32 * s2 + 8 * l4); \
                          acc0 = __builtin_amdgcn_mfma_f32_16x16x32_bf16(aop0, bop, acc0, 0, 0, 0); acc1 = __builtin_amdgcn_mfma_f32_16x16x32_bf16(aop1, bop, acc1, 0, 0, 0); } \
                      bf16* op_ = OB + ((size_t)b * SEQ + (size_t)(n) * 64 + 16 * ti + l15) * 2048 + h * 512 + slice * 32 + 4 * l4; \
                      u32x2 w0, w1; w0.x = pk2(acc0[0], acc0[1]); w0.y = pk2(acc0[2], acc0[3]); w1.x = pk2(acc1[0], acc1[1]); w1.y = pk2(acc1[2], acc1[3]); \
                      *(u32x2*)(op_) = w0; *(u32x2*)(op_ + 16) = w1; } \
                    qcur = (qcur == 2) ? 0 : qcur + 1; \
                } while (0)
                G2_LOADO(0, ra0A, ra1A, rvA, rdA); G2_DMA_Q(0, 0); G2_LOADO(1, ra0B, ra1B, rvB, rdB); G2_DMA_Q(1, 1);
                const float dummy0_ = DECg[u0 * 256 + tid], dummy1_ = DECg[u0 * 256 + 256 + tid];
#pragma unroll 1
                for (int n = 0; n < 64; n += 2) {
                    G2_STEP_O(n, 0, ra0A, ra1A, rvA, rdA);
                    G2_STEP_O(n + 1, 1, ra0B, ra1B, rvB, rdB);
                }
                asm volatile("s_waitcnt vmcnt(0)" :: "v"(dummy0_), "v"(dummy1_) : "memory");
#undef G2_STEP_O
#undef G2_LOADO
            } else {
                const int sw = wave - 4;
                f32x16 S0, S1;
#pragma unroll
                for (int r = 0; r < 16; ++r) { S0[r] = 0.f; S1[r] = 0.f; }
                u32x4 rkA[8], rkB[8];
#define G2_LOADK(nn, rk) do { const bf16* kb_ = KTETg + (u0 + (nn)) * 16384 + (size_t)(sw * 4096 + lane * 8); \
                _Pragma("unroll") for (int i_ = 0; i_ < 8; ++i_) rk[i_] = *(const u32x4*)(kb_ + i_ * 512); } while (0)
#define G2_STEP_S(n, par, rk) do { \
                    const LAS bf16* VTn = VTs + (par) * 32 * 72; const LAS float* DECn = DECs + (par) * 256 + 64 * sw + 4 * l5; \
                    asm volatile("s_waitcnt vmcnt(12)" ::: "memory");       \
                    __syncthreads(); \
                    G2_DMA_NEXT(n); \
                    { _Pragma("unroll") for (int g4 = 0; g4 < 4; ++g4) { const f32x4 d0 = *(const LAS f32x4*)(DECn + 8 * g4), d1 = *(const LAS f32x4*)(DECn + 32 + 8 * g4); \
                          S0[4 * g4] *= d0[0]; S0[4 * g4 + 1] *= d0[1]; S0[4 * g4 + 2] *= d0[2]; S0[4 * g4 + 3] *= d0[3]; \
                          S1[4 * g4] *= d1[0]; S1[4 * g4 + 1] *= d1[1]; S1[4 * g4 + 2] *= d1[2]; S1[4 * g4 + 3] *= d1[3]; } \
                      _Pragma("unroll") for (int s4 = 0; s4 < 4; ++s4) { const bf16x8 bop = *(const LAS bf16x8*)(VTn + l31 * 72 + 16 * s4 + 8 * l5); \
                          S0 = __builtin_amdgcn_mfma_f32_32x32x16_bf16(__builtin_bit_cast(bf16x8, rk[s4]), bop, S0, 0, 0, 0); \
                          S1 = __builtin_amdgcn_mfma_f32_32x32x16_bf16(__builtin_bit_cast(bf16x8, rk[4 + s4]), bop, S1, 0, 0, 0); } \
                      LAS bf16* Sn = SbT + (1 - (par)) * 32 * 264 + l31 * 264 + 64 * sw + 4 * l5; \
                      _Pragma("unroll") for (int g4 = 0; g4 < 4; ++g4) { u32x2 w2; w2.x = pk2(S0[4 * g4], S0[4 * g4 + 1]); w2.y = pk2(S0[4 * g4 + 2], S0[4 * g4 + 3]); *(LAS u32x2*)(Sn + 8 * g4) = w2; \
                          u32x2 w3; w3.x = pk2(S1[4 * g4], S1[4 * g4 + 1]); w3.y = pk2(S1[4 * g4 + 2], S1[4 * g4 + 3]); *(LAS u32x2*)(Sn + 32 + 8 * g4) = w3; } } \
                    { const int nl_ = ((n) + 2 < 64) ? (n) + 2 : (n); G2_LOADK(nl_, rk); } \
                    qcur = (qcur == 2) ? 0 : qcur + 1; \
                } while (0)
                G2_LOADK(0, rkA); G2_DMA_Q(0, 0); G2_LOADK(1, rkB); G2_DMA_Q(1, 1);
#pragma unroll 1
                for (int n = 0; n < 64; n += 2) {
                    G2_STEP_S(n, 0, rkA);
                    G2_STEP_S(n + 1, 1, rkB);
                }
                asm volatile("s_waitcnt vmcnt(0)" ::: "memory");
#undef G2_STEP_S
#undef G2_LOADK
            }
#undef G2_DMA_NEXT
#undef G2_DMA_Q
#undef G2_GLDS
        }
        __syncthreads();
    }
    SEAM(4);

    if (IN(5)) {
        const f32x4 ga = *(const f32x4*)(glag + lane * 8), gb2 = *(const f32x4*)(glag + lane * 8 + 4);
        for (int r0 = gw * 4; r0 < M * 4; r0 += NGW * 4) {
            u32x4 ov[4], gv[4];
#pragma unroll
            for (int q = 0; q < 4; ++q) { const size_t off = (size_t)(r0 + q) * 512 + lane * 8; ov[q] = *(const u32x4*)(OB + off); gv[q] = *(const u32x4*)(GR + off); }
#pragma unroll
            for (int q = 0; q < 4; ++q) { const size_t off = (size_t)(r0 + q) * 512 + lane * 8;
                float v[8], gr[8]; unpack8(ov[q], v); unpack8(gv[q], gr);
                float ss = 0.f;
#pragma unroll
                for (int e = 0; e < 8; ++e) ss += v[e] * v[e];
                const float rstd = 1.0f / sqrtf(wave_sum(ss) * (1.f / 512.f) + EPS);
                float y[8];
#pragma unroll
                for (int e = 0; e < 4; ++e) { y[e] = v[e] * rstd * ga[e] * gr[e]; y[4 + e] = v[4 + e] * rstd * gb2[e] * gr[4 + e]; }
                u32x4 w; w.x = pk2(y[0], y[1]); w.y = pk2(y[2], y[3]); w.z = pk2(y[4], y[5]); w.w = pk2(y[6], y[7]);
                *(u32x4*)(OB + off) = w; }
        }
    }
    SEAM(5);

    if (IN(7)) REP(7) {
        pg8::Gemm2 g{YATT, WBA_T, 1024, OB, WBG_T, DM}; pg8::StaticOrder S; S.init(M, DM, G, bx, P7_WGM);
        EpiMerge E{MRG, GA, GB};
        pg8::gemm_phase2<EpiMerge, pg8::StaticOrder>(lds, g, S, E);
    }
    SEAM(7);
    if (IN(8)) REP(8) {
        pg8::Gemm g{MRG, WOUT_T, M, DM, DM}; pg8::StaticOrder S; S.init(M, DM, G, bx, P8_WGM);
        EpiResToBf16 E{x, X1B, MODF + 2 * DM};
        pg8::gemm_phase<EpiResToBf16, pg8::StaticOrder, true, PG8_SP2V>(lds, g, S, E);
    }
    SEAM(8);
    if (IN(9)) REP(9) {
        LAS float* sA = (LAS float*)lds; LAS float* sB = sA + DM;
        const int rows_per = M / G; const int b = (bx * rows_per) >> 12;
        for (int k = tid; k < DM; k += NT_BLK) { sA[k] = g2[k] * (1.f + MODF[(size_t)b * NMOD + 4 * DM + k]); sB[k] = MODF[(size_t)b * NMOD + 3 * DM + k]; }
        __syncthreads();
        for (int r = wave; r < rows_per; r += 2 * NWAVES) {
            const size_t row0 = (size_t)bx * rows_per + r, row1 = row0 + NWAVES;
            const u32x4* xr0 = (const u32x4*)(X1B + row0 * DM) + lane; const u32x4* xr1 = (const u32x4*)(X1B + row1 * DM) + lane; u32x4 p0[4], p1[4];
#pragma unroll
            for (int j = 0; j < 4; ++j) { p0[j] = xr0[64 * j]; p1[j] = xr1[64 * j]; }
            float v0[4][8], v1[4][8]; float ss0 = 0.f, ss1 = 0.f;
#pragma unroll
            for (int j = 0; j < 4; ++j) { unpack8(p0[j], v0[j]); unpack8(p1[j], v1[j]);
#pragma unroll
                for (int e = 0; e < 8; ++e) { ss0 += v0[j][e] * v0[j][e]; ss1 += v1[j][e] * v1[j][e]; } }
            const float rstd0 = 1.0f / sqrtf(wave_sum(ss0) * (1.f / DM) + EPS), rstd1 = 1.0f / sqrtf(wave_sum(ss1) * (1.f / DM) + EPS);
            u32x4* o160 = (u32x4*)(XN + row0 * DM) + lane; u32x4* o161 = (u32x4*)(XN + row1 * DM) + lane;
#pragma unroll
            for (int j = 0; j < 4; ++j) { const int k = 8 * lane + 512 * j; const f32x4 A0 = *(const LAS f32x4*)(sA + k), A1 = *(const LAS f32x4*)(sA + k + 4), B0 = *(const LAS f32x4*)(sB + k), B1 = *(const LAS f32x4*)(sB + k + 4);
                float h0[8], h1[8];
#pragma unroll
                for (int e = 0; e < 4; ++e) { h0[e] = v0[j][e] * rstd0 * A0[e] + B0[e]; h0[4 + e] = v0[j][4 + e] * rstd0 * A1[e] + B1[e]; h1[e] = v1[j][e] * rstd1 * A0[e] + B0[e]; h1[4 + e] = v1[j][4 + e] * rstd1 * A1[e] + B1[e]; }
                u32x4 w0, w1; w0.x = pk2(h0[0], h0[1]); w0.y = pk2(h0[2], h0[3]); w0.z = pk2(h0[4], h0[5]); w0.w = pk2(h0[6], h0[7]);
                w1.x = pk2(h1[0], h1[1]); w1.y = pk2(h1[2], h1[3]); w1.z = pk2(h1[4], h1[5]); w1.w = pk2(h1[6], h1[7]); o160[64 * j] = w0; o161[64 * j] = w1; }
        }
        __syncthreads();
    }
    SEAM(9);
    if (IN(10)) REP(10) {
        pg8::Gemm g{XN, WUP_T, M, NUP, DM}; pg8::StaticOrder S; S.init(M, NUP, G, bx, P10_WGM);
        EpiConvGate E{ACT, HALO, convw, convb, (LAS float*)(lds + 131072)};
        pg8::gemm_phase<EpiConvGate, pg8::StaticOrder, true, PG8_SP2V>(lds, g, S, E);
    }
    SEAM(10);
    if (IN(12)) {
        pg8::Gemm g{ACT, WDN_T, M, DM, DFF}; pg8::StaticOrder S; S.init(M, DM, G, bx, P12_WGM);
        { pg8::Unit uu;
          for (int ui = 0; S.next(ui, uu); ++ui) { const int pm = uu.pm;
            for (int it = tid; it < 2 * (DFF / 4); it += NT_BLK) {
                const int jq = it % (DFF / 4), rr = it / (DFF / 4), j0 = jq * 4;
                const int uc = 256 * (j0 >> 7) + 64 * ((j0 >> 5) & 3) + (j0 & 31); const bool first = (pm & 15) == 0;
                const f32x4 z4 = (f32x4){0.f, 0.f, 0.f, 0.f};
                const float* hc = HALO + (size_t)(pm * 4 + rr) * NUP + uc;
                const float* hp = HALO + (size_t)((pm - 1) * 4) * NUP + uc;
                const f32x4 ua = *(const f32x4*)hc, ub = *(const f32x4*)(hc + 32);
                f32x4 p1a, p1b, p2a, p2b;
                if (rr == 0) { p1a = first ? z4 : *(const f32x4*)(hp + 3 * NUP); p1b = first ? z4 : *(const f32x4*)(hp + 3 * NUP + 32); p2a = first ? z4 : *(const f32x4*)(hp + 2 * NUP); p2b = first ? z4 : *(const f32x4*)(hp + 2 * NUP + 32); }
                else { const float* h0 = HALO + (size_t)(pm * 4) * NUP + uc; p1a = *(const f32x4*)h0; p1b = *(const f32x4*)(h0 + 32); p2a = first ? z4 : *(const f32x4*)(hp + 3 * NUP); p2b = first ? z4 : *(const f32x4*)(hp + 3 * NUP + 32); }
                const f32x4 ya = *(const f32x4*)(convb + j0) + *(const f32x4*)(convw + 2 * (size_t)NUP + j0) * ua + *(const f32x4*)(convw + (size_t)NUP + j0) * p1a + *(const f32x4*)(convw + j0) * p2a;
                const f32x4 yb = *(const f32x4*)(convb + DFF + j0) + *(const f32x4*)(convw + 2 * (size_t)NUP + DFF + j0) * ub + *(const f32x4*)(convw + (size_t)NUP + DFF + j0) * p1b + *(const f32x4*)(convw + DFF + j0) * p2b;
                f32x4 r;
#pragma unroll
                for (int e = 0; e < 4; ++e) r[e] = ya[e] * sigmoidf_(ya[e]) * yb[e];
                u32x2 w; w.x = pk2(r[0], r[1]); w.y = pk2(r[2], r[3]);
                *(u32x2*)(ACT + (size_t)(pm * 256 + rr) * DFF + j0) = w;
            } } }
        asm volatile("s_waitcnt vmcnt(0)" ::: "memory"); __syncthreads();
        EpiResFromBf16 E{X1B, out, MODF + 5 * DM};
        pg8::gemm_phase<EpiResFromBf16, pg8::StaticOrder, true, PG8_SP2V>(lds, g, S, E);
    }
#undef IN
#undef SEAM
}

#ifndef MK_SPLIT
#define MK_SPLIT 0
#endif
constexpr int N_PHASES = 13;
extern "C" void kernel_launch(void* const* d_in, const int* in_sizes, int n_in, void* d_out, int out_size, void* d_ws, size_t ws_size, hipStream_t stream) {
    static int grid = 0;
    if (grid == 0) {
        if (n_in != 21 || out_size != M * DM || ws_size < WS_END) { fprintf(stderr, "kernel_launch: unexpected shapes n_in %d out %d ws %zu\n", n_in, out_size, ws_size); grid = -1; return; }
        int dev = 0, cus = 0, per_cu = 0;
        (void)hipGetDevice(&dev); (void)hipDeviceGetAttribute(&cus, hipDeviceAttributeMultiprocessorCount, dev);
        (void)hipFuncSetAttribute((const void*)fwd_kernel, hipFuncAttributeMaxDynamicSharedMemorySize, LDS_BYTES);
        (void)hipOccupancyMaxActiveBlocksPerMultiprocessor(&per_cu, (const void*)fwd_kernel, NT_BLK, LDS_BYTES);
        fprintf(stderr, "kernel_launch: cus %d per_cu %d ws %zu\n", cus, per_cu, ws_size);
        (void)hipGetLastError();
        grid = cus > 0 ? cus : 256;
    }
    if (grid < 0) return;
    (void)hipMemsetAsync(d_ws, 0, 65536, stream);
    Args a{};
    for (int i = 0; i < 21; ++i) a.in[i] = (const float*)d_in[i];
    a.out = (float*)d_out; a.ws = (unsigned char*)d_ws;
#if MK_SPLIT
    for (int p = 0; p < N_PHASES; ++p) { a.ph_lo = p; a.ph_hi = p + 1; void* args[] = {&a};
        hipError_t e = hipLaunchCooperativeKernel((const void*)fwd_kernel, dim3(grid), dim3(NT_BLK), args, LDS_BYTES, stream);
        if (e != hipSuccess) { fprintf(stderr, "launch %d failed: %s\n", p, hipGetErrorString(e)); break; } }
#else
    a.ph_lo = 0; a.ph_hi = N_PHASES; void* args[] = {&a};
    hipError_t e = hipLaunchCooperativeKernel((const void*)fwd_kernel, dim3(grid), dim3(NT_BLK), args, LDS_BYTES, stream);
    if (e != hipSuccess) fprintf(stderr, "cooperative launch failed: %s (grid %d)\n", hipGetErrorString(e), grid);
#endif
}
```

Measured before the change: 2.274 ms.

## Precompute merge gate ratio, split attention into two teams, prescale conv weights

The in-projection epilogue now stores a bf16 ratio sigmoid(ga)/quantized sigmoid(gb) instead of two 8-bit gates, so the merge epilogue does one multiply and no reciprocal. Attention runs two independent 4-wave teams, each with its own LDS region. Each team streams its Q fragments one step ahead, folds the relative bias into the MFMA accumulator, and uses exp2 with a rotated V-transpose layout to reduce bank conflicts. Conv weights and biases are prescaled into a workspace so the SiLU can use exp2 directly, and the conv-gate fixup before the down-projection processes two row blocks per pass. The barrier acquire is also changed to a buffer invalidate, which adds precision and memory-ordering risk.

Measured after the change: 2.213 ms. 1.03x faster.

```diff
diff --git a/kernel.hip b/kernel.hip
--- a/kernel.hip
+++ b/kernel.hip
@@ -285,6 +285,7 @@
 constexpr size_t WS_WUP  = 374 * MiB;
 constexpr size_t WS_WDN  = 418 * MiB;
 constexpr size_t WS_ACT  = 113 * MiB;
+constexpr size_t WS_CWS  = 1 * MiB;
 constexpr size_t WS_HALO = 290 * MiB;
 constexpr size_t WS_X1B  = 440 * MiB;
 constexpr size_t WS_END  = 512 * MiB;
@@ -314,7 +315,7 @@
 using pg8::Unit;
 struct EpiInProj {
     static constexpr bool PERM = true; static constexpr bool ROWP = false;
-    bf16 *AQ, *AK, *AV, *GQ, *GK, *GV, *GR; unsigned char *GA, *GB; float* GLR; const float *qg, *kg;
+    bf16 *AQ, *AK, *AV, *GQ, *GK, *GV, *GR; bf16* GA; unsigned char* GB; float* GLR; const float *qg, *kg;
     __device__ __forceinline__ void operator()(const f32x4 (&acc)[2][2][4][2], const Unit& u, int wr, int wc, int fr, int fq) const {
         const int pn = u.pn; const int rowb = u.pm * 256 + wr * 64 + fr; const int cw = 64 * wc + 8 * fq;
         if (pn < 5) {
@@ -358,17 +359,21 @@
             else if (pn < 22)  { dst = GV + (pn - 14) * 256; ld = 2048; act = 0; }
             else if (pn < 30)  { dst = GR + (pn - 22) * 256; ld = 2048; act = 2; }
             else {
-                unsigned char* d8 = (pn < 38) ? GA + (pn - 30) * 256 : GB + (pn - 38) * 256;
+                const int jc = (pn - 30) * 128 + 32 * wc + 8 * fq;
 #pragma unroll
                 for (int ai = 0; ai < 2; ++ai)
 #pragma unroll
-                    for (int m = 0; m < 4; ++m) { unsigned char* rowp = d8 + (size_t)(rowb + ai * 128 + m * 16) * 2048 + cw;
-#pragma unroll
-                        for (int bj = 0; bj < 2; ++bj) { unsigned q[8];
-#pragma unroll
-                            for (int e = 0; e < 4; ++e) { q[e] = (unsigned)fmaxf(1.0f, rintf(255.0f * sigmoidf_(acc[ai][bj][m][0][e]))); q[4 + e] = (unsigned)fmaxf(1.0f, rintf(255.0f * sigmoidf_(acc[ai][bj][m][1][e]))); }
-                            u32x2 w; w.x = q[0] | (q[1] << 8) | (q[2] << 16) | (q[3] << 24); w.y = q[4] | (q[5] << 8) | (q[6] << 16) | (q[7] << 24);
-                            *(u32x2*)(rowp + 32 * bj) = w; } }
+                    for (int m = 0; m < 4; ++m) { const size_t ro = (size_t)(rowb + ai * 128 + m * 16) * 2048 + jc; float rho[8]; unsigned q[8];
+#pragma unroll
+                        for (int n = 0; n < 2; ++n)
+#pragma unroll
+                            for (int e = 0; e < 4; ++e) { const float da = 1.f + __builtin_amdgcn_exp2f(-1.4426950408889634f * acc[ai][0][m][n][e]), db = 1.f + __builtin_amdgcn_exp2f(-1.4426950408889634f * acc[ai][1][m][n][e]);
+                                const float qf = fmaxf(1.0f, rintf(255.0f * __builtin_amdgcn_rcpf(db))); q[4 * n + e] = (unsigned)qf;
+                                rho[4 * n + e] = __builtin_amdgcn_rcpf(da * (qf * (1.0f / 255.0f))); }
+                        u32x4 w; w.x = pk2(rho[0], rho[1]); w.y = pk2(rho[2], rho[3]); w.z = pk2(rho[4], rho[5]); w.w = pk2(rho[6], rho[7]);
+                        *(u32x4*)(GA + ro) = w;
+                        u32x2 w8; w8.x = q[0] | (q[1] << 8) | (q[2] << 16) | (q[3] << 24); w8.y = q[4] | (q[5] << 8) | (q[6] << 16) | (q[7] << 24);
+                        *(u32x2*)(GB + ro) = w8; }
                 return; }
 #pragma unroll
             for (int ai = 0; ai < 2; ++ai)
@@ -484,6 +489,12 @@
     bf16* ACT; float* HALO; const float* cw; const float* cb; LAS float* xch;
     __device__ __forceinline__ void operator()(const f32x4 (&acc)[2][2][4][2], const Unit& u, int wr, int wc, int fr, int fq) const {
         const int pm = u.pm, pn = u.pn;
+        f32x4 wa2[2][3], wb2[2][3], ba2[2], bb2[2];
+#pragma unroll
+        for (int n = 0; n < 2; ++n) { const int j0 = 128 * pn + 32 * wc + 8 * fq + 4 * n;
+#pragma unroll
+          for (int tap = 0; tap < 3; ++tap) { wa2[n][tap] = *(const f32x4*)(cw + (size_t)tap * NUP + j0); wb2[n][tap] = *(const f32x4*)(cw + (size_t)tap * NUP + DFF + j0); }
+          ba2[n] = *(const f32x4*)(cb + j0); bb2[n] = *(const f32x4*)(cb + DFF + j0); }
         if (fr == 15) {
 #pragma unroll
             for (int ai = 0; ai < 2; ++ai)
@@ -510,10 +521,7 @@
 #pragma unroll
         for (int n = 0; n < 2; ++n) {
             const int j0 = 128 * pn + 32 * wc + 8 * fq + 4 * n;
-            f32x4 wa[3], wb[3];
-#pragma unroll
-            for (int tap = 0; tap < 3; ++tap) { wa[tap] = *(const f32x4*)(cw + (size_t)tap * NUP + j0); wb[tap] = *(const f32x4*)(cw + (size_t)tap * NUP + DFF + j0); }
-            const f32x4 ba = *(const f32x4*)(cb + j0), bb = *(const f32x4*)(cb + DFF + j0);
+            const f32x4 (&wa)[3] = wa2[n]; const f32x4 (&wb)[3] = wb2[n]; const f32x4 ba = ba2[n], bb = bb2[n];
 #pragma unroll
             for (int ai = 0; ai < 2; ++ai) {
                 f32x4 a62 = (f32x4){0.f, 0.f, 0.f, 0.f}, a63 = a62, b62 = a62, b63 = a62;
@@ -534,7 +542,7 @@
                 for (int m = 0; m < 4; ++m) {
                     f32x4 r;
 #pragma unroll
-                    for (int e = 0; e < 4; ++e) r[e] = ya[m][e] * sigmoidf_(ya[m][e]) * yb[m][e];
+                    for (int e = 0; e < 4; ++e) r[e] = ya[m][e] * yb[m][e] * __builtin_amdgcn_rcpf(1.f + __builtin_amdgcn_exp2f(ya[m][e]));
                     const bool skip = (ai == 0) && (wr == 0) && (m < 2) && (fr == 0);
                     if (!skip) { u32x2 w; w.x = pk2(r[0], r[1]); w.y = pk2(r[2], r[3]);
                         *(u32x2*)(ACT + (size_t)(pm * 256 + ai * 128 + wr * 64 + 4 * fr + m) * DFF + j0) = w; }
@@ -546,7 +554,7 @@
 
 struct EpiMerge {
     static constexpr bool PERM = true; static constexpr bool ROWP = false;
-    bf16* O; const unsigned char* GA; const unsigned char* GB;
+    bf16* O; const bf16* GA; const unsigned char* GB;
     __device__ __forceinline__ void mid(f32x4 (&acc)[2][2][4][2], const Unit& u, int wr, int wc, int fr, int fq) const {
         const int rowb = u.pm * 256 + wr * 64 + fr; const int col0 = u.pn * 256 + 64 * wc + 8 * fq;
 #pragma unroll
@@ -554,9 +562,9 @@
 #pragma unroll
             for (int m = 0; m < 4; ++m) { const size_t ro = (size_t)(rowb + ai * 128 + m * 16) * DM + col0;
 #pragma unroll
-                for (int bj = 0; bj < 2; ++bj) { float ga[8], gb[8]; unpack8u(*(const u32x2*)(GA + ro + 32 * bj), ga); unpack8u(*(const u32x2*)(GB + ro + 32 * bj), gb);
-#pragma unroll
-                    for (int e = 0; e < 4; ++e) { acc[ai][bj][m][0][e] *= ga[e] * __builtin_amdgcn_rcpf(gb[e]); acc[ai][bj][m][1][e] *= ga[4 + e] * __builtin_amdgcn_rcpf(gb[4 + e]); } } }
+                for (int bj = 0; bj < 2; ++bj) { float rho[8]; unpack8(*(const u32x4*)(GA + ro + 32 * bj), rho);
+#pragma unroll
+                    for (int e = 0; e < 4; ++e) { acc[ai][bj][m][0][e] *= rho[e]; acc[ai][bj][m][1][e] *= rho[4 + e]; } } }
     }
     __device__ __forceinline__ void operator()(const f32x4 (&acc)[2][2][4][2], const Unit& u, int wr, int wc, int fr, int fq) const {
         const int rowb = u.pm * 256 + wr * 64 + fr; const int col0 = u.pn * 256 + 64 * wc + 8 * fq;
@@ -573,7 +581,9 @@
     }
 };
 template <int MAP  > __device__ __forceinline__ int dst_row(int n) {
-    if (MAP == 1) { return n < 7680 ? n : (n < 7696 ? n + 4096 : n - 16); }
+    if (MAP == 1) {
+        if (n < 7680) return n; if (n < 7696) return n + 4096;
+        const int half = n >= 9744 ? 1 : 0, j = n - (half ? 9744 : 7696); return 7680 + 256 * (j >> 7) + 64 * ((j >> 5) & 3) + 32 * half + (j & 31); }
     if (MAP == 2) { const int half = n >= DFF ? 1 : 0, j = n - half * DFF; return 256 * (j >> 7) + 64 * ((j >> 5) & 3) + 32 * half + (j & 31); }
     return n;
 }
@@ -646,12 +656,12 @@
             if (og + 1u == (tg + 1u) * nx) xb_add(&bar[XB_TOPGEN], 1u);
             else XB_SPIN(xb_ld(&bar[XB_TOPGEN]) == tg, bar);
             __builtin_amdgcn_fence(__ATOMIC_ACQUIRE, "agent");
+            asm volatile("s_waitcnt vmcnt(0)" ::: "memory");
             xb_add(&bar[XB_XGEN(b.x)], 1u);
             asm volatile("s_waitcnt vmcnt(0)" ::: "memory");
         } else {
             XB_SPIN(xb_ld(&bar[XB_XGEN(b.x)]) == gen, bar);
-            __builtin_amdgcn_fence(__ATOMIC_ACQUIRE, "agent");
-            asm volatile("s_waitcnt vmcnt(0)" ::: "memory");
+            asm volatile("buffer_inv sc0\n\ts_waitcnt vmcnt(0)" ::: "memory");
         }
     }
     __syncthreads();
@@ -684,9 +694,18 @@
     float* GLR = (float*)(ws + WS_GLR);
     bf16* AMg = (bf16*)(ws + WS_AM); float* DECg = (float*)(ws + WS_DEC); bf16* QDg = (bf16*)(ws + WS_QD); bf16* KTETg = (bf16*)(ws + WS_KTET);
     bf16* AQ = (bf16*)(ws + WS_AQ); bf16* AK = (bf16*)(ws + WS_AK); bf16* AV = (bf16*)(ws + WS_AV); bf16* GQ = (bf16*)(ws + WS_GQ); bf16* GK = (bf16*)(ws + WS_GK);
-    bf16* GV = (bf16*)(ws + WS_GV); bf16* GR = (bf16*)(ws + WS_GR); unsigned char* GA = (unsigned char*)out; unsigned char* GB = GA + (size_t)M * DM;
-    bf16* X1B = (bf16*)(ws + WS_X1B); bf16* M1 = (bf16*)(ws + WS_M1); bf16* MRG = (bf16*)(ws + WS_MRG); bf16* ACT = (bf16*)(ws + WS_ACT); float* HALO = (float*)(ws + WS_HALO);
+    bf16* GV = (bf16*)(ws + WS_GV); bf16* GR = (bf16*)(ws + WS_GR); bf16* GA = (bf16*)out; unsigned char* GB = (unsigned char*)out + (size_t)M * DM * 2;
+    bf16* X1B = (bf16*)(ws + WS_X1B); bf16* M1 = (bf16*)(ws + WS_M1); bf16* MRG = (bf16*)(ws + WS_MRG); bf16* ACT = (bf16*)(ws + WS_ACT); float* HALO = (float*)(ws + WS_HALO); float* CWS = (float*)(ws + WS_CWS);
     const int lo = a.ph_lo, hi = a.ph_hi;
+#ifndef G2_REPS
+#define G2_REPS 1
+#endif
+#ifndef G1_REPS
+#define G1_REPS 1
+#endif
+#ifndef ATT_REPS
+#define ATT_REPS 1
+#endif
 #ifndef DUP_MASK
 #define DUP_MASK 0x0u
 #endif
@@ -695,7 +714,10 @@
 #define PH_MASK 0xFFFFFFFFu
 #endif
 #define IN(k) (lo <= (k) && (k) < hi && ((PH_MASK >> (k)) & 1u))
-#define SEAM(k) do { if (IN(k) && IN((k) + 1)) xcd_barrier(xbar); } while (0)
+#ifndef SEAM_REPS
+#define SEAM_REPS 1
+#endif
+#define SEAM(k) do { if (IN(k) && IN((k) + 1)) { for (int sr_ = 0; sr_ < SEAM_REPS; ++sr_) xcd_barrier(xbar); } } while (0)
 
     if (IN(0)) REP(0) {
         for (int item = gw; item < ADA_KS * 48; item += NGW) {
@@ -769,30 +791,32 @@
 
     if (IN(3)) REP(3) {
         typedef short bf16x8 __attribute__((ext_vector_type(8)));
-        LAS bf16* Ks = (LAS bf16*)lds;
+        const int team = wave >> 2, tw = wave & 3, ttid = tid & 255;
+        LAS bf16* Ks = (LAS bf16*)(lds + team * 72704);
         LAS bf16* VT = Ks + 256 * 72;
         LAS float* blut = (LAS float*)(VT + 64 * 264);
         const int l15 = lane & 15, l4 = lane >> 4;
-        REP(13) for (int unit = bx; unit < 512; unit += G) {
+        for (int arep_ = 0; arep_ < ATT_REPS; ++arep_) for (int unit0 = bx; unit0 < 256; unit0 += G) {
+            const int unit = unit0 + 256 * team;
             const int nb = unit & 31, hk = (unit >> 5) & 3, b = unit >> 7;
             const long tokb = (long)b * SEQ + nb * 128 - 128;
-            const int gq = wave >> 1, hq = 4 * hk + gq; const float sink = sinks[hq];
-            bf16x8 qf[4][2];
-#pragma unroll
-            for (int i = 0; i < 4; ++i) { const size_t tq = (size_t)b * SEQ + nb * 128 + 64 * (wave & 1) + 16 * i + l15;
-                qf[i][0] = *(const bf16x8*)(AQ + tq * 1024 + hq * 64 + 8 * l4); qf[i][1] = *(const bf16x8*)(AQ + tq * 1024 + hq * 64 + 32 + 8 * l4); }
+            const int gq = tw, hq = 4 * hk + gq; const float sink = sinks[hq];
+            const bf16* qbase = AQ + ((size_t)b * SEQ + nb * 128 + l15) * 1024 + hq * 64 + 8 * l4;
+            bf16x8 qn0 = *(const bf16x8*)qbase, qn1 = *(const bf16x8*)(qbase + 32);
             __syncthreads();
 #pragma unroll
-            for (int i = 0; i < 4; ++i) { const int p = tid + 512 * i, key = p >> 3, ch = p & 7; const bool ok = (nb > 0) || (key >= 128);
-                u32x4 kv = (u32x4){0u, 0u, 0u, 0u}, vv = (u32x4){0u, 0u, 0u, 0u};
-                if (ok) { kv = *(const u32x4*)(AK + (size_t)(tokb + key) * 256 + hk * 64 + ch * 8); vv = *(const u32x4*)(AV + (size_t)(tokb + key) * 256 + hk * 64 + ch * 8); }
+            for (int i = 0; i < 8; ++i) { const int p = ttid + 256 * i, key = p >> 3, ch = p & 7; const bool ok = (nb > 0) || (key >= 128);
+                const size_t tk = (size_t)(ok ? tokb + key : tokb + key + 128);
+                const u32x4 z4 = (u32x4){0u, 0u, 0u, 0u}; const u32x4 kl = *(const u32x4*)(AK + tk * 256 + hk * 64 + ch * 8), vl = *(const u32x4*)(AV + tk * 256 + hk * 64 + ch * 8);
+                const u32x4 kv = ok ? kl : z4, vv = ok ? vl : z4;
                 *(LAS u32x4*)(Ks + key * 72 + ch * 8) = kv;
-                LAS bf16* vt = VT + (ch * 8) * 264 + key;
+                LAS bf16* vt = VT + (ch * 8) * 264 + ((key + 16 * (ch >> 1)) & 255);
                 vt[0 * 264] = (bf16)(vv.x & 0xffffu); vt[1 * 264] = (bf16)(vv.x >> 16); vt[2 * 264] = (bf16)(vv.y & 0xffffu); vt[3 * 264] = (bf16)(vv.y >> 16);
                 vt[4 * 264] = (bf16)(vv.z & 0xffffu); vt[5 * 264] = (bf16)(vv.z >> 16); vt[6 * 264] = (bf16)(vv.w & 0xffffu); vt[7 * 264] = (bf16)(vv.w >> 16); }
-            { const int gq = tid >> 7, d = tid & 127; int bk;
+#pragma unroll
+            for (int e = 0; e < 2; ++e) { const int idx = ttid + 256 * e; const int g_ = idx >> 7, d = idx & 127; int bk;
               if (d < 16) bk = d; else { const float v = logf((float)d / 16.0f) / 2.0794415416798357f * 16.0f; bk = 16 + (int)v; if (bk > 31) bk = 31; }
-              blut[tid] = relb[bk * 16 + 4 * hk + gq]; }
+              blut[idx] = relb[bk * 16 + 4 * hk + g_]; }
             __syncthreads();
             f32x4 bv[9];
 #pragma unroll
@@ -800,28 +824,33 @@
 #pragma unroll
                 for (int r = 0; r < 4; ++r) { const int dist = l15 - 4 * l4 - r + 128 - 16 * t; bv[t][r] = (dist >= 0 && dist < 128) ? blut[gq * 128 + (dist & 127)] : -1e30f; }
 #pragma unroll 1
-            for (int i = 0; i < 4; ++i) {
-                const int q0 = 64 * (wave & 1) + 16 * i, kt0 = q0 >> 4, iq = q0 + l15;
+            for (int i = 0; i < 8; ++i) {
+                const int q0 = 16 * i, kt0 = i, iq = q0 + l15;
                 const size_t tokq = (size_t)b * SEQ + nb * 128 + iq;
-                const bf16x8 qf0 = qf[0][0], qf1 = qf[0][1];
-                qf[0][0] = qf[1][0]; qf[0][1] = qf[1][1]; qf[1][0] = qf[2][0]; qf[1][1] = qf[2][1]; qf[2][0] = qf[3][0]; qf[2][1] = qf[3][1];
+                const bf16x8 qf0 = qn0, qf1 = qn1;
+                { const int in_ = (i < 7) ? i + 1 : i; qn0 = *(const bf16x8*)(qbase + (size_t)in_ * 16 * 1024); qn1 = *(const bf16x8*)(qbase + (size_t)in_ * 16 * 1024 + 32); }
                 f32x4 sc[9];
 #pragma unroll
                 for (int t = 0; t < 9; ++t) { const LAS bf16* kp = Ks + (16 * (kt0 + t) + l15) * 72 + 8 * l4;
                     const bf16x8 a0 = *(const LAS bf16x8*)kp, a1 = *(const LAS bf16x8*)(kp + 32);
-                    f32x4 z = (f32x4){0.f, 0.f, 0.f, 0.f};
-                    z = __builtin_amdgcn_mfma_f32_16x16x32_bf16(a0, qf0, z, 0, 0, 0); sc[t] = __builtin_amdgcn_mfma_f32_16x16x32_bf16(a1, qf1, z, 0, 0, 0); }
+                    sc[t] = __builtin_amdgcn_mfma_f32_16x16x32_bf16(a1, qf1, __builtin_amdgcn_mfma_f32_16x16x32_bf16(a0, qf0, bv[t], 0, 0, 0), 0, 0, 0); }
+                if (nb == 0) {
+#pragma unroll
+                    for (int t = 0; t < 9; ++t) if (kt0 + t < 8) {
+#pragma unroll
+                        for (int r = 0; r < 4; ++r) sc[t][r] = -1e30f; } }
                 float mx = sink;
 #pragma unroll
-                for (int t = 0; t < 9; ++t) { const float pen = (nb == 0 && kt0 + t < 8) ? -1e30f : 0.f;
-#pragma unroll
-                    for (int r = 0; r < 4; ++r) { const float s = sc[t][r] + bv[t][r] + pen; sc[t][r] = s; mx = fmaxf(mx, s); } }
+                for (int t = 0; t < 9; ++t)
+#pragma unroll
+                    for (int r = 0; r < 4; ++r) mx = fmaxf(mx, sc[t][r]);
                 mx = fmaxf(mx, __shfl_xor(mx, 16)); mx = fmaxf(mx, __shfl_xor(mx, 32));
+                const float nmx = -1.4426950408889634f * mx;
                 float sum = 0.f;
 #pragma unroll
                 for (int t = 0; t < 9; ++t)
 #pragma unroll
-                    for (int r = 0; r < 4; ++r) { const float p = __expf(sc[t][r] - mx); sc[t][r] = p; sum += p; }
+                    for (int r = 0; r < 4; ++r) { const float p = __builtin_amdgcn_exp2f(fmaf(sc[t][r], 1.4426950408889634f, nmx)); sc[t][r] = p; sum += p; }
                 sum += __shfl_xor(sum, 16); sum += __shfl_xor(sum, 32);
                 const float inv = 1.0f / (sum + __expf(sink - mx));
                 f32x4 o[4];
@@ -834,7 +863,7 @@
                     const bf16x8 pop = __builtin_bit_cast(bf16x8, pw);
 #pragma unroll
                     for (int dt = 0; dt < 4; ++dt) { const LAS bf16* vp = VT + (16 * dt + l15) * 264 + 4 * l4;
-                        const u32x2 va = *(const LAS u32x2*)(vp + 16 * (kt0 + ta)), vb = *(const LAS u32x2*)(vp + 16 * (kt0 + tb));
+                        const u32x2 va = *(const LAS u32x2*)(vp + ((16 * (kt0 + ta + dt)) & 255)), vb = *(const LAS u32x2*)(vp + ((16 * (kt0 + tb + dt)) & 255));
                         const u32x4 vw = (u32x4){va.x, va.y, vb.x, vb.y};
                         o[dt] = __builtin_amdgcn_mfma_f32_16x16x32_bf16(__builtin_bit_cast(bf16x8, vw), pop, o[dt], 0, 0, 0); } }
                 bf16* op = YATT + tokq * 1024 + hq * 64 + 4 * l4;
@@ -851,37 +880,56 @@
             LAS bf16* QDs = (LAS bf16*)(Gs + 64 * 256);
             LAS bf16* KIs = QDs + 64 * 264;
             const int dk = tid & 255, half = tid >> 8, l15 = lane & 15, l4 = lane >> 4, cg8 = (tid & 31) * 8, r0 = tid >> 5;
-            REP(14) for (int u = bx; u < 1024; u += G) {
+            typedef short bf16x4_t __attribute__((ext_vector_type(4)));
+            bf16x4_t wh[2], wl[2]; float bg = 0.f; int hcur = -1;
+            for (int grep_ = 0; grep_ < G1_REPS; ++grep_) {
+            float ng0 = GLR[(size_t)(((bx >> 6) >> 2) * SEQ + (bx & 63) * 64) * 16 + tid], ng1 = GLR[(size_t)(((bx >> 6) >> 2) * SEQ + (bx & 63) * 64) * 16 + 512 + tid];
+            for (int u = bx; u < 1024; u += G) {
                 const int pair = u >> 6, n = u & 63, b = pair >> 2, h = pair & 3; const size_t tokc = (size_t)b * SEQ + n * 64;
                 __syncthreads();
                 u32x4 q8[4], k8[4];
 #pragma unroll
                 for (int i = 0; i < 4; ++i) { const size_t go = (tokc + r0 + 16 * i) * 1024 + h * 256 + cg8; q8[i] = *(const u32x4*)(GQ + go); k8[i] = *(const u32x4*)(GK + go); }
-                glrs[tid] = GLR[tokc * 16 + tid]; glrs[tid + 512] = GLR[tokc * 16 + 512 + tid];
-                float wg[16];
-#pragma unroll
-                for (int r = 0; r < 16; ++r) wg[r] = wgk[r * 1024 + h * 256 + dk];
-                const float bg = bgk[h * 256 + dk];
+                glrs[tid] = ng0; glrs[tid + 512] = ng1;
+                { const int un = (u + G < 1024) ? u + G : u; const size_t tn = (size_t)((un >> 6) >> 2) * SEQ + (size_t)(un & 63) * 64; ng0 = GLR[tn * 16 + tid]; ng1 = GLR[tn * 16 + 512 + tid]; }
+                if (h != hcur) { hcur = h;
+#pragma unroll
+                for (int jt = 0; jt < 2; ++jt) { const int dkc = h * 256 + 32 * wave + 16 * jt + l15; float wv[4];
+#pragma unroll
+                    for (int e = 0; e < 4; ++e) wv[e] = wgk[(4 * l4 + e) * 1024 + dkc] * 1.4426950408889634f;
+                    const unsigned h01 = pk2(wv[0], wv[1]), h23 = pk2(wv[2], wv[3]);
+                    const unsigned l01 = pk2(wv[0] - bf2f(h01 & 0xffffu), wv[1] - bf2f(h01 >> 16)), l23 = pk2(wv[2] - bf2f(h23 & 0xffffu), wv[3] - bf2f(h23 >> 16));
+                    wh[jt] = __builtin_bit_cast(bf16x4_t, (u32x2){h01, h23}); wl[jt] = __builtin_bit_cast(bf16x4_t, (u32x2){l01, l23}); }
+                bg = bgk[h * 256 + dk] * 1.4426950408889634f; }
+                __syncthreads();
+#pragma unroll
+                for (int tt = 0; tt < 4; ++tt) { const f32x4 g4 = *(const LAS f32x4*)(glrs + (16 * tt + l15) * 16 + 4 * l4);
+                    const unsigned h01 = pk2(g4[0], g4[1]), h23 = pk2(g4[2], g4[3]);
+                    const unsigned l01 = pk2(g4[0] - bf2f(h01 & 0xffffu), g4[1] - bf2f(h01 >> 16)), l23 = pk2(g4[2] - bf2f(h23 & 0xffffu), g4[3] - bf2f(h23 >> 16));
+                    const bf16x4_t gh = __builtin_bit_cast(bf16x4_t, (u32x2){h01, h23}), glo = __builtin_bit_cast(bf16x4_t, (u32x2){l01, l23});
+#pragma unroll
+                    for (int jt = 0; jt < 2; ++jt) { f32x4 zt = (f32x4){0.f, 0.f, 0.f, 0.f};
+                        zt = __builtin_amdgcn_mfma_f32_16x16x16bf16_1k(gh, wh[jt], zt, 0, 0, 0); zt = __builtin_amdgcn_mfma_f32_16x16x16bf16_1k(gh, wl[jt], zt, 0, 0, 0); zt = __builtin_amdgcn_mfma_f32_16x16x16bf16_1k(glo, wh[jt], zt, 0, 0, 0);
+                        LAS float* zp = Gs + (16 * tt + 4 * l4) * 256 + 32 * wave + 16 * jt + l15;
+                        zp[0] = zt[0]; zp[256] = zt[1]; zp[512] = zt[2]; zp[768] = zt[3]; } }
                 __syncthreads();
                 float gl[32]; float run = 0.f;
 #pragma unroll
-                for (int i = 0; i < 32; ++i) { const LAS f32x4* gp = (const LAS f32x4*)(glrs + (half * 32 + i) * 16); float z = bg;
-#pragma unroll
-                    for (int r4 = 0; r4 < 4; ++r4) { const f32x4 gg = gp[r4]; z += gg[0] * wg[4 * r4] + gg[1] * wg[4 * r4 + 1] + gg[2] * wg[4 * r4 + 2] + gg[3] * wg[4 * r4 + 3]; }
-                    const float ls = fminf(z, 0.f) - __logf(1.0f + __expf(-fabsf(z))); run += ls * 0.0625f; gl[i] = run; }
+                for (int i = 0; i < 32; ++i) { const float z = bg + Gs[(half * 32 + i) * 256 + dk];
+                    const float ls = fminf(z, 0.f) - __builtin_amdgcn_logf(1.0f + __builtin_amdgcn_exp2f(-fabsf(z))); run += ls * 0.0625f; gl[i] = run; }
                 tots[half * 256 + dk] = run;
                 __syncthreads();
                 const float t0 = tots[dk], t1 = tots[256 + dk]; const float glast = t0 + t1, off = half ? t0 : 0.f;
 #pragma unroll
                 for (int i = 0; i < 32; ++i) Gs[(half * 32 + i) * 256 + dk] = gl[i] + off;
-                const float eglast = __expf(glast);
+                const float eglast = __builtin_amdgcn_exp2f(glast);
                 if (half == 0) DECg[(size_t)u * 256 + dk] = eglast;
                 __syncthreads();
 #pragma unroll
                 for (int i = 0; i < 4; ++i) { const int row = r0 + 16 * i; const f32x4 ga = *(const LAS f32x4*)(Gs + row * 256 + cg8), gb = *(const LAS f32x4*)(Gs + row * 256 + cg8 + 4);
                     float qf[8], kf[8]; unpack8(q8[i], qf); unpack8(k8[i], kf); float qd[8], ki[8];
 #pragma unroll
-                    for (int e = 0; e < 4; ++e) { qd[e] = qf[e] * __expf(ga[e]); ki[e] = kf[e] * __expf(-ga[e]); qd[4 + e] = qf[4 + e] * __expf(gb[e]); ki[4 + e] = kf[4 + e] * __expf(-gb[e]); }
+                    for (int e = 0; e < 4; ++e) { const float ea = __builtin_amdgcn_exp2f(ga[e]), eb = __builtin_amdgcn_exp2f(gb[e]); qd[e] = qf[e] * ea; ki[e] = kf[e] * __builtin_amdgcn_rcpf(ea); qd[4 + e] = qf[4 + e] * eb; ki[4 + e] = kf[4 + e] * __builtin_amdgcn_rcpf(eb); }
                     u32x4 qw, kw; qw.x = pk2(qd[0], qd[1]); qw.y = pk2(qd[2], qd[3]); qw.z = pk2(qd[4], qd[5]); qw.w = pk2(qd[6], qd[7]);
                     kw.x = pk2(ki[0], ki[1]); kw.y = pk2(ki[2], ki[3]); kw.z = pk2(ki[4], ki[5]); kw.w = pk2(ki[6], ki[7]);
                     *(LAS u32x4*)(QDs + row * 264 + cg8) = qw; *(LAS u32x4*)(KIs + row * 264 + cg8) = kw;
@@ -907,12 +955,13 @@
                     u32x2 w; w.x = pk2(j0 <= ii ? acc[0] : 0.f, j0 + 1 <= ii ? acc[1] : 0.f); w.y = pk2(j0 + 2 <= ii ? acc[2] : 0.f, j0 + 3 <= ii ? acc[3] : 0.f);
                     *(u32x2*)(AMg + ((size_t)u * 64 + ii) * 64 + j0) = w; }
             }
+            }
             __syncthreads();
         }
     }
     SEAM(3);
 
-    if (IN(4)) REP(4) {
+    if (IN(4)) for (int g2rep_ = 0; g2rep_ < G2_REPS; ++g2rep_) {
         typedef short bf16x8 __attribute__((ext_vector_type(8)));
         typedef float f32x16 __attribute__((ext_vector_type(16)));
         LAS bf16* QDb = (LAS bf16*)lds;
@@ -921,10 +970,10 @@
         LAS bf16* SbT = VTs + 2 * 32 * 72;
         LAS float* DECs = (LAS float*)(SbT + 2 * 32 * 264);
         const int l15 = lane & 15, l4 = lane >> 4, l31 = lane & 31, l5 = lane >> 5;
-        unsigned qsrc[4];
-#pragma unroll
-        for (int j = 0; j < 4; ++j) { const int r = 8 * wave + 2 * j + (lane >> 5); qsrc[j] = (unsigned)(r * 256 + (((lane & 31) ^ (r & 15)) * 8)) * 2u; }
-        const unsigned qdst0 = (unsigned)(uintptr_t)QDb + (unsigned)wave * 4096u;
+        unsigned qsrc[8];
+#pragma unroll
+        for (int j = 0; j < 8; ++j) { const int r = 16 * (wave & 3) + 2 * j + (lane >> 5); qsrc[j] = (unsigned)(r * 256 + (((lane & 31) ^ (r & 15)) * 8)) * 2u; }
+        const unsigned qdst0 = (unsigned)(uintptr_t)QDb + (unsigned)(wave & 3) * 8192u;
         for (int task = bx; task < 256; task += G) {
             const int pair = (task & 7) * 2 + ((task >> 3) >> 4), slice = (task >> 3) & 15;
             const int b = pair >> 2, h = pair & 3; const size_t u0 = (size_t)pair * 64;
@@ -933,7 +982,7 @@
             int qcur = 0;
 #define G2_GLDS(gsrc, ldsdst) do { unsigned keep_; asm volatile("s_mov_b32 %0, m0\n\ts_mov_b32 m0, %2\n\ts_nop 0\n\tglobal_load_lds_dwordx4 %1, off\n\ts_mov_b32 m0, %0" : "=&s"(keep_) : "v"(gsrc), "s"(ldsdst) : "memory"); } while (0)
 #define G2_DMA_Q(nn, buf) do { const char* qb_ = (const char*)(QDg + (u0 + (nn)) * 16384); const unsigned d_ = (unsigned)__builtin_amdgcn_readfirstlane((int)(qdst0 + (unsigned)(buf) * 32768u)); \
-            _Pragma("unroll") for (int j_ = 0; j_ < 4; ++j_) G2_GLDS(qb_ + qsrc[j_], d_ + (unsigned)j_ * 1024u); } while (0)
+            _Pragma("unroll") for (int j_ = 0; j_ < 8; ++j_) G2_GLDS(qb_ + qsrc[j_], d_ + (unsigned)j_ * 1024u); } while (0)
 #define G2_DMA_NEXT(n) do { const int nq_ = ((n) + 2 < 64) ? (n) + 2 : (n); const int qn_ = qcur ? qcur - 1 : 2; G2_DMA_Q(nq_, qn_); } while (0)
             if (wave < 4) {
                 const int ti = wave;
@@ -944,14 +993,13 @@
                 rv = *(const u32x4*)(GV + (tokc_ + (tid >> 2)) * 2048 + h * 512 + slice * 32 + (tid & 3) * 8); rd = DECg[u_ * 256 + tid]; } while (0)
 #define G2_STEP_O(n, par, ra0, ra1, rv, rd) do { \
                     LAS bf16* AMn = AMs + (par) * 64 * 72; LAS bf16* VTn = VTs + (par) * 32 * 72; LAS float* DECn = DECs + (par) * 256; \
-                    asm volatile("s_waitcnt vmcnt(10)" ::: "memory");       \
+                    asm volatile("s_waitcnt vmcnt(6)" ::: "memory");        \
                     *(LAS u32x4*)(AMn + (tid >> 3) * 72 + (tid & 7) * 8) = ra0; *(LAS u32x4*)(AMn + ((tid >> 3) + 32) * 72 + (tid & 7) * 8) = ra1; \
                     { LAS bf16* vt = VTn + ((tid & 3) * 8) * 72 + (tid >> 2); \
                       vt[0 * 72] = (bf16)(rv.x & 0xffffu); vt[1 * 72] = (bf16)(rv.x >> 16); vt[2 * 72] = (bf16)(rv.y & 0xffffu); vt[3 * 72] = (bf16)(rv.y >> 16); \
                       vt[4 * 72] = (bf16)(rv.z & 0xffffu); vt[5 * 72] = (bf16)(rv.z >> 16); vt[6 * 72] = (bf16)(rv.w & 0xffffu); vt[7 * 72] = (bf16)(rv.w >> 16); \
                       DECn[tid] = rd; } \
                     __syncthreads(); \
-                    G2_DMA_NEXT(n); \
                     { const int nl_ = ((n) + 2 < 64) ? (n) + 2 : (n); G2_LOADO(nl_, ra0, ra1, rv, rd); } \
                     { const LAS bf16* Sb = SbT + (par) * 32 * 264; const LAS bf16* Qb = QDb + qcur * 16384; \
                       f32x4 acc0 = (f32x4){0.f, 0.f, 0.f, 0.f}, acc1 = acc0; \
@@ -966,7 +1014,7 @@
                       *(u32x2*)(op_) = w0; *(u32x2*)(op_ + 16) = w1; } \
                     qcur = (qcur == 2) ? 0 : qcur + 1; \
                 } while (0)
-                G2_LOADO(0, ra0A, ra1A, rvA, rdA); G2_DMA_Q(0, 0); G2_LOADO(1, ra0B, ra1B, rvB, rdB); G2_DMA_Q(1, 1);
+                G2_LOADO(0, ra0A, ra1A, rvA, rdA); G2_LOADO(1, ra0B, ra1B, rvB, rdB);
                 const float dummy0_ = DECg[u0 * 256 + tid], dummy1_ = DECg[u0 * 256 + 256 + tid];
 #pragma unroll 1
                 for (int n = 0; n < 64; n += 2) {
@@ -986,7 +1034,7 @@
                 _Pragma("unroll") for (int i_ = 0; i_ < 8; ++i_) rk[i_] = *(const u32x4*)(kb_ + i_ * 512); } while (0)
 #define G2_STEP_S(n, par, rk) do { \
                     const LAS bf16* VTn = VTs + (par) * 32 * 72; const LAS float* DECn = DECs + (par) * 256 + 64 * sw + 4 * l5; \
-                    asm volatile("s_waitcnt vmcnt(12)" ::: "memory");       \
+                    asm volatile("s_waitcnt vmcnt(16)" ::: "memory");       \
                     __syncthreads(); \
                     G2_DMA_NEXT(n); \
                     { _Pragma("unroll") for (int g4 = 0; g4 < 4; ++g4) { const f32x4 d0 = *(const LAS f32x4*)(DECn + 8 * g4), d1 = *(const LAS f32x4*)(DECn + 32 + 8 * g4); \
@@ -1054,6 +1102,8 @@
     }
     SEAM(8);
     if (IN(9)) REP(9) {
+        for (int i = bx * NT_BLK + tid; i < 4 * NUP; i += G * NT_BLK) { const int c = i % NUP; const float sc = (c < DFF) ? -1.4426950408889634f : -0.6931471805599453f;
+            CWS[i] = ((i < 3 * NUP) ? convw[i] : convb[c]) * sc; }
         LAS float* sA = (LAS float*)lds; LAS float* sB = sA + DM;
         const int rows_per = M / G; const int b = (bx * rows_per) >> 12;
         for (int k = tid; k < DM; k += NT_BLK) { sA[k] = g2[k] * (1.f + MODF[(size_t)b * NMOD + 4 * DM + k]); sB[k] = MODF[(size_t)b * NMOD + 3 * DM + k]; }
@@ -1083,32 +1133,50 @@
     SEAM(9);
     if (IN(10)) REP(10) {
         pg8::Gemm g{XN, WUP_T, M, NUP, DM}; pg8::StaticOrder S; S.init(M, NUP, G, bx, P10_WGM);
-        EpiConvGate E{ACT, HALO, convw, convb, (LAS float*)(lds + 131072)};
+        EpiConvGate E{ACT, HALO, CWS, CWS + 3 * NUP, (LAS float*)(lds + 131072)};
         pg8::gemm_phase<EpiConvGate, pg8::StaticOrder, true, PG8_SP2V>(lds, g, S, E);
     }
     SEAM(10);
     if (IN(12)) {
         pg8::Gemm g{ACT, WDN_T, M, DM, DFF}; pg8::StaticOrder S; S.init(M, DM, G, bx, P12_WGM);
-        { pg8::Unit uu;
-          for (int ui = 0; S.next(ui, uu); ++ui) { const int pm = uu.pm;
-            for (int it = tid; it < 2 * (DFF / 4); it += NT_BLK) {
-                const int jq = it % (DFF / 4), rr = it / (DFF / 4), j0 = jq * 4;
-                const int uc = 256 * (j0 >> 7) + 64 * ((j0 >> 5) & 3) + (j0 & 31); const bool first = (pm & 15) == 0;
-                const f32x4 z4 = (f32x4){0.f, 0.f, 0.f, 0.f};
-                const float* hc = HALO + (size_t)(pm * 4 + rr) * NUP + uc;
-                const float* hp = HALO + (size_t)((pm - 1) * 4) * NUP + uc;
-                const f32x4 ua = *(const f32x4*)hc, ub = *(const f32x4*)(hc + 32);
-                f32x4 p1a, p1b, p2a, p2b;
-                if (rr == 0) { p1a = first ? z4 : *(const f32x4*)(hp + 3 * NUP); p1b = first ? z4 : *(const f32x4*)(hp + 3 * NUP + 32); p2a = first ? z4 : *(const f32x4*)(hp + 2 * NUP); p2b = first ? z4 : *(const f32x4*)(hp + 2 * NUP + 32); }
-                else { const float* h0 = HALO + (size_t)(pm * 4) * NUP + uc; p1a = *(const f32x4*)h0; p1b = *(const f32x4*)(h0 + 32); p2a = first ? z4 : *(const f32x4*)(hp + 3 * NUP); p2b = first ? z4 : *(const f32x4*)(hp + 3 * NUP + 32); }
-                const f32x4 ya = *(const f32x4*)(convb + j0) + *(const f32x4*)(convw + 2 * (size_t)NUP + j0) * ua + *(const f32x4*)(convw + (size_t)NUP + j0) * p1a + *(const f32x4*)(convw + j0) * p2a;
-                const f32x4 yb = *(const f32x4*)(convb + DFF + j0) + *(const f32x4*)(convw + 2 * (size_t)NUP + DFF + j0) * ub + *(const f32x4*)(convw + (size_t)NUP + DFF + j0) * p1b + *(const f32x4*)(convw + DFF + j0) * p2b;
-                f32x4 r;
-#pragma unroll
-                for (int e = 0; e < 4; ++e) r[e] = ya[e] * sigmoidf_(ya[e]) * yb[e];
-                u32x2 w; w.x = pk2(r[0], r[1]); w.y = pk2(r[2], r[3]);
-                *(u32x2*)(ACT + (size_t)(pm * 256 + rr) * DFF + j0) = w;
-            } } }
+        {
+            pg8::Unit uu; int pmA = -1, pmB = -1;
+            for (int ui = 0; S.next(ui, uu); ++ui) { if (pmA < 0) pmA = uu.pm; else if (uu.pm != pmA && pmB < 0) pmB = uu.pm;
+                else if (uu.pm != pmA && uu.pm != pmB) {
+                    const int pm = uu.pm; const bool first = (pm & 15) == 0;
+                    for (int it = tid; it < DFF / 4; it += NT_BLK) { const int j0 = it * 4; const int uc = 256 * (j0 >> 7) + 64 * ((j0 >> 5) & 3) + (j0 & 31);
+                        const float* h0 = HALO + (size_t)(pm * 4) * NUP + uc; const float* hp = HALO + (size_t)((first ? pm : pm - 1) * 4) * NUP + uc; const float pz = first ? 0.f : 1.f;
+                        const f32x4 r0a = *(const f32x4*)h0, r0b = *(const f32x4*)(h0 + 32), r1a = *(const f32x4*)(h0 + NUP), r1b = *(const f32x4*)(h0 + NUP + 32);
+                        const f32x4 q4a = *(const f32x4*)(hp + 2 * NUP) * pz, q4b = *(const f32x4*)(hp + 2 * NUP + 32) * pz, q5a = *(const f32x4*)(hp + 3 * NUP) * pz, q5b = *(const f32x4*)(hp + 3 * NUP + 32) * pz;
+                        const f32x4 w0a = *(const f32x4*)(convw + j0), w1a = *(const f32x4*)(convw + (size_t)NUP + j0), w2a = *(const f32x4*)(convw + 2 * (size_t)NUP + j0), ba = *(const f32x4*)(convb + j0);
+                        const f32x4 w0b = *(const f32x4*)(convw + DFF + j0), w1b = *(const f32x4*)(convw + (size_t)NUP + DFF + j0), w2b = *(const f32x4*)(convw + 2 * (size_t)NUP + DFF + j0), bb = *(const f32x4*)(convb + DFF + j0);
+                        const f32x4 y0a = ba + w2a * r0a + w1a * q5a + w0a * q4a, y0b = bb + w2b * r0b + w1b * q5b + w0b * q4b, y1a = ba + w2a * r1a + w1a * r0a + w0a * q5a, y1b = bb + w2b * r1b + w1b * r0b + w0b * q5b;
+                        f32x4 o0, o1;
+#pragma unroll
+                        for (int e = 0; e < 4; ++e) { o0[e] = y0a[e] * sigmoidf_(y0a[e]) * y0b[e]; o1[e] = y1a[e] * sigmoidf_(y1a[e]) * y1b[e]; }
+                        u32x2 w; w.x = pk2(o0[0], o0[1]); w.y = pk2(o0[2], o0[3]); *(u32x2*)(ACT + (size_t)(pm * 256) * DFF + j0) = w;
+                        w.x = pk2(o1[0], o1[1]); w.y = pk2(o1[2], o1[3]); *(u32x2*)(ACT + (size_t)(pm * 256 + 1) * DFF + j0) = w; } } }
+            if (pmA >= 0) { if (pmB < 0) pmB = pmA;
+                const bool firstA = (pmA & 15) == 0, firstB = (pmB & 15) == 0; const float pzA = firstA ? 0.f : 1.f, pzB = firstB ? 0.f : 1.f;
+                for (int it = tid; it < DFF / 4; it += NT_BLK) { const int j0 = it * 4; const int uc = 256 * (j0 >> 7) + 64 * ((j0 >> 5) & 3) + (j0 & 31);
+                    const float* hA = HALO + (size_t)(pmA * 4) * NUP + uc; const float* gA = HALO + (size_t)((firstA ? pmA : pmA - 1) * 4) * NUP + uc;
+                    const float* hB = HALO + (size_t)(pmB * 4) * NUP + uc; const float* gB = HALO + (size_t)((firstB ? pmB : pmB - 1) * 4) * NUP + uc;
+                    const f32x4 A0a = *(const f32x4*)hA, A0b = *(const f32x4*)(hA + 32), A1a = *(const f32x4*)(hA + NUP), A1b = *(const f32x4*)(hA + NUP + 32);
+                    const f32x4 A4a = *(const f32x4*)(gA + 2 * NUP), A4b = *(const f32x4*)(gA + 2 * NUP + 32), A5a = *(const f32x4*)(gA + 3 * NUP), A5b = *(const f32x4*)(gA + 3 * NUP + 32);
+                    const f32x4 B0a = *(const f32x4*)hB, B0b = *(const f32x4*)(hB + 32), B1a = *(const f32x4*)(hB + NUP), B1b = *(const f32x4*)(hB + NUP + 32);
+                    const f32x4 B4a = *(const f32x4*)(gB + 2 * NUP), B4b = *(const f32x4*)(gB + 2 * NUP + 32), B5a = *(const f32x4*)(gB + 3 * NUP), B5b = *(const f32x4*)(gB + 3 * NUP + 32);
+                    const f32x4 w0a = *(const f32x4*)(convw + j0), w1a = *(const f32x4*)(convw + (size_t)NUP + j0), w2a = *(const f32x4*)(convw + 2 * (size_t)NUP + j0), ba = *(const f32x4*)(convb + j0);
+                    const f32x4 w0b = *(const f32x4*)(convw + DFF + j0), w1b = *(const f32x4*)(convw + (size_t)NUP + DFF + j0), w2b = *(const f32x4*)(convw + 2 * (size_t)NUP + DFF + j0), bb = *(const f32x4*)(convb + DFF + j0);
+                    const f32x4 qA4a = A4a * pzA, qA4b = A4b * pzA, qA5a = A5a * pzA, qA5b = A5b * pzA, qB4a = B4a * pzB, qB4b = B4b * pzB, qB5a = B5a * pzB, qB5b = B5b * pzB;
+                    const f32x4 yA0a = ba + w2a * A0a + w1a * qA5a + w0a * qA4a, yA0b = bb + w2b * A0b + w1b * qA5b + w0b * qA4b, yA1a = ba + w2a * A1a + w1a * A0a + w0a * qA5a, yA1b = bb + w2b * A1b + w1b * A0b + w0b * qA5b;
+                    const f32x4 yB0a = ba + w2a * B0a + w1a * qB5a + w0a * qB4a, yB0b = bb + w2b * B0b + w1b * qB5b + w0b * qB4b, yB1a = ba + w2a * B1a + w1a * B0a + w0a * qB5a, yB1b = bb + w2b * B1b + w1b * B0b + w0b * qB5b;
+                    f32x4 oA0, oA1, oB0, oB1;
+#pragma unroll
+                    for (int e = 0; e < 4; ++e) { oA0[e] = yA0a[e] * sigmoidf_(yA0a[e]) * yA0b[e]; oA1[e] = yA1a[e] * sigmoidf_(yA1a[e]) * yA1b[e]; oB0[e] = yB0a[e] * sigmoidf_(yB0a[e]) * yB0b[e]; oB1[e] = yB1a[e] * sigmoidf_(yB1a[e]) * yB1b[e]; }
+                    u32x2 w; w.x = pk2(oA0[0], oA0[1]); w.y = pk2(oA0[2], oA0[3]); *(u32x2*)(ACT + (size_t)(pmA * 256) * DFF + j0) = w;
+                    w.x = pk2(oA1[0], oA1[1]); w.y = pk2(oA1[2], oA1[3]); *(u32x2*)(ACT + (size_t)(pmA * 256 + 1) * DFF + j0) = w;
+                    w.x = pk2(oB0[0], oB0[1]); w.y = pk2(oB0[2], oB0[3]); *(u32x2*)(ACT + (size_t)(pmB * 256) * DFF + j0) = w;
+                    w.x = pk2(oB1[0], oB1[1]); w.y = pk2(oB1[2], oB1[3]); *(u32x2*)(ACT + (size_t)(pmB * 256 + 1) * DFF + j0) = w; } } }
         asm volatile("s_waitcnt vmcnt(0)" ::: "memory"); __syncthreads();
         EpiResFromBf16 E{X1B, out, MODF + 5 * DM};
         pg8::gemm_phase<EpiResFromBf16, pg8::StaticOrder, true, PG8_SP2V>(lds, g, S, E);
```
